# Optimization experiments

Measured on AMD Instinct MI355X. Metric: run time of the kernel, lower is better.

Reference implementation:

```python
"""Hybrid decoder trunk: DEPTH layers, each = pre-RMSNorm -> two parallel causal token mixers
(gated DeltaNet linear attention and a multi-scale causal pooling mixer) fed by one combined
input projection, merged with per-channel sigmoid gates and one output projection, residual add;
then pre-RMSNorm -> gated MLP with a causal depthwise convolution (ConvGLU style), residual add.
Final RMSNorm.

Input  x: (BATCH, SEQ, D_MODEL) float32
Output y: (BATCH, SEQ, D_MODEL)
"""
import jax, jax.numpy as jnp
from jax import lax
import numpy as np

D_MODEL = 2048
BATCH = 4
SEQ = 4096
DEPTH = 4

N_HEADS = 16
HEAD_DIM = 128
D_LIN = N_HEADS * HEAD_DIM
CONV_QKV = 4
CHUNK = 64
POOL_WINDOWS = (2, 4, 8, 16)
N_POOL_GROUPS = len(POOL_WINDOWS)
D_POOL = D_MODEL
POOL_GROUP_DIM = D_POOL // N_POOL_GROUPS
D_FF = 5632
CONV_FFN = 3
EPS = 1e-6
D_IN_PROJ = 4 * D_LIN + 2 * N_HEADS + D_POOL + 2 * D_MODEL


def rmsnorm(x, w):
    xf = x.astype(jnp.float32)
    y = xf * lax.rsqrt(jnp.mean(xf * xf, axis=-1, keepdims=True) + EPS)
    return (y * w.astype(jnp.float32)).astype(x.dtype)


def l2norm(x):
    xf = x.astype(jnp.float32)
    return xf * lax.rsqrt(jnp.sum(xf * xf, axis=-1, keepdims=True) + EPS)


def causal_dwconv(x, w):
    width = w.shape[0]
    seq = x.shape[1]
    xp = jnp.pad(x, ((0, 0), (width - 1, 0), (0, 0)))
    y = xp[:, 0:seq] * w[0]
    for j in range(1, width):
        y = y + xp[:, j:j + seq] * w[j]
    return y


def gated_delta_rule(q, k, v, g, beta):
    """Chunked gated delta rule.
    q, k: (B, S, H, Dk) (l2-normalised, q pre-scaled); v: (B, S, H, Dv); g: (B, S, H) log-decay;
    beta: (B, S, H). Recurrence: S_t = a_t S_{t-1} + beta_t k_t (v_t - a_t S_{t-1}^T k_t)^T,
    o_t = S_t^T q_t with a_t = exp(g_t). Returns (B, S, H, Dv) float32."""
    f32 = jnp.float32
    q, k, v, g, beta = (t.astype(f32) for t in (q, k, v, g, beta))
    bsz, seq, nh, dk = q.shape
    dv = v.shape[-1]
    pad = (-seq) % CHUNK
    if pad:
        q, k, v = (jnp.pad(t, ((0, 0), (0, pad), (0, 0), (0, 0))) for t in (q, k, v))
        g, beta = (jnp.pad(t, ((0, 0), (0, pad), (0, 0))) for t in (g, beta))
    n_chunks = (seq + pad) // CHUNK

    def to_chunks(t):
        return t.reshape(bsz, n_chunks, CHUNK, nh, t.shape[-1]).transpose(0, 3, 1, 2, 4)

    q, k, v = to_chunks(q), to_chunks(k), to_chunks(v)
    g = g.reshape(bsz, n_chunks, CHUNK, nh).transpose(0, 3, 1, 2)
    beta = beta.reshape(bsz, n_chunks, CHUNK, nh).transpose(0, 3, 1, 2)
    g = jnp.cumsum(g, axis=-1)

    tril = jnp.tril(jnp.ones((CHUNK, CHUNK), dtype=bool))
    strict = jnp.tril(jnp.ones((CHUNK, CHUNK), dtype=bool), k=-1)
    diff = g[..., :, None] - g[..., None, :]
    decay = jnp.exp(jnp.where(tril, diff, -jnp.inf))

    k_beta = k * beta[..., None]
    v_beta = v * beta[..., None]
    lmat = jnp.where(strict, jnp.einsum('bhnid,bhnjd->bhnij', k_beta, k) * decay, 0.0)
    amat = lmat + jnp.eye(CHUNK, dtype=f32)
    rhs = jnp.concatenate([v_beta, k_beta * jnp.exp(g)[..., None]], axis=-1)
    sol = lax.linalg.triangular_solve(amat, rhs, left_side=True, lower=True, unit_diagonal=True)
    u_val = sol[..., :dv]
    w_cum = sol[..., dv:]

    attn_intra = jnp.einsum('bhnid,bhnjd->bhnij', q, k) * decay
    q_decay = q * jnp.exp(g)[..., None]
    k_to_end = k * jnp.exp(g[..., -1:] - g)[..., None]
    chunk_decay = jnp.exp(g[..., -1])

    xs = tuple(jnp.moveaxis(t, 2, 0) for t in (u_val, w_cum, q_decay, attn_intra, k_to_end, chunk_decay))

    def step(state, inp):
        u_c, w_c, qd_c, at_c, ke_c, dec_c = inp
        v_new = u_c - jnp.einsum('bhcd,bhdv->bhcv', w_c, state)
        o_c = jnp.einsum('bhcd,bhdv->bhcv', qd_c, state) + jnp.einsum('bhij,bhjv->bhiv', at_c, v_new)
        state = state * dec_c[..., None, None] + jnp.einsum('bhcd,bhcv->bhdv', ke_c, v_new)
        return state, o_c

    state0 = jnp.zeros((bsz, nh, dk, dv), dtype=f32)
    _, o = lax.scan(step, state0, xs)
    o = o.transpose(1, 0, 3, 2, 4).reshape(bsz, n_chunks * CHUNK, nh, dv)
    return o[:, :seq]


def causal_multiscale_pool(u):
    """u: (B, S, G, Cg). Group g: trailing mean over the last POOL_WINDOWS[g] positions
    (fewer at the sequence start, padding excluded) minus the token itself. Cumulative-sum form."""
    seq = u.shape[1]
    uf = u.astype(jnp.float32)
    cs = jnp.pad(jnp.cumsum(uf, axis=1), ((0, 0), (1, 0), (0, 0), (0, 0)))
    t = jnp.arange(seq)
    outs = []
    for gi, win in enumerate(POOL_WINDOWS):
        hi = cs[:, 1:, gi]
        lo = cs[:, jnp.maximum(t + 1 - win, 0), gi]
        cnt = jnp.minimum(t + 1, win).astype(jnp.float32)
        outs.append((hi - lo) / cnt[None, :, None])
    pooled = jnp.stack(outs, axis=2)
    return (pooled - uf).astype(u.dtype)


def setup_inputs(seed: int = 0) -> dict:
    key = jax.random.key(seed)
    ks = jax.random.split(key, 20)
    f32 = jnp.float32

    def nrm(k, shape, scale):
        return jax.random.normal(k, shape, f32) * scale

    def gain(k, shape):
        return 1.0 + 0.02 * jax.random.normal(k, shape, f32)

    x = jax.random.normal(ks[0], (BATCH, SEQ, D_MODEL), f32)
    a_init = jax.random.uniform(ks[4], (DEPTH, N_HEADS), f32, 1.0, 16.0)
    dt = jnp.exp(jax.random.uniform(ks[5], (DEPTH, N_HEADS), f32, np.log(1e-3), np.log(1e-1)))
    dt_bias = dt + jnp.log(-jnp.expm1(-dt))
    return {
        "x": x,
        "norm_mix_w": gain(ks[1], (DEPTH, D_MODEL)),
        "w_in": nrm(ks[2], (DEPTH, D_MODEL, D_IN_PROJ), D_MODEL ** -0.5),
        "conv_qkv_w": nrm(ks[3], (DEPTH, CONV_QKV, 3 * D_LIN), CONV_QKV ** -0.5),
        "a_log": jnp.log(a_init),
        "dt_bias": dt_bias,
        "gdn_norm_w": gain(ks[6], (DEPTH, HEAD_DIM)),
        "pool_w": nrm(ks[7], (DEPTH, N_POOL_GROUPS, POOL_GROUP_DIM, POOL_GROUP_DIM), POOL_GROUP_DIM ** -0.5),
        "pool_scale": gain(ks[8], (DEPTH, D_POOL)),
        "w_out": nrm(ks[9], (DEPTH, D_MODEL, D_MODEL), D_MODEL ** -0.5),
        "norm_ffn_w": gain(ks[10], (DEPTH, D_MODEL)),
        "w_up": nrm(ks[11], (DEPTH, D_MODEL, 2 * D_FF), D_MODEL ** -0.5),
        "conv_ffn_w": nrm(ks[12], (DEPTH, CONV_FFN, D_FF), CONV_FFN ** -0.5),
        "conv_ffn_b": nrm(ks[13], (DEPTH, D_FF), 0.02),
        "w_down": nrm(ks[14], (DEPTH, D_FF, D_MODEL), D_FF ** -0.5),
        "norm_final_w": gain(ks[15], (D_MODEL,)),
    }


def reference(x, norm_mix_w, w_in, conv_qkv_w, a_log, dt_bias, gdn_norm_w, pool_w, pool_scale,
              w_out, norm_ffn_w, w_up, conv_ffn_w, conv_ffn_b, w_down, norm_final_w):
    bsz, seq, _ = x.shape
    splits = np.cumsum([D_LIN, D_LIN, D_LIN, D_LIN, N_HEADS, N_HEADS, D_POOL, D_MODEL]).tolist()
    for l in range(DEPTH):
        h = rmsnorm(x, norm_mix_w[l])
        proj = jnp.einsum('bsd,de->bse', h, w_in[l])
        q, k, v, z, b_raw, a_raw, p_in, g_a, g_b = jnp.split(proj, splits, axis=-1)

        qkv = jax.nn.silu(causal_dwconv(jnp.concatenate([q, k, v], axis=-1), conv_qkv_w[l]))
        q, k, v = jnp.split(qkv, 3, axis=-1)
        q = l2norm(q.reshape(bsz, seq, N_HEADS, HEAD_DIM)) * (HEAD_DIM ** -0.5)
        k = l2norm(k.reshape(bsz, seq, N_HEADS, HEAD_DIM))
        v = v.reshape(bsz, seq, N_HEADS, HEAD_DIM)
        beta = jax.nn.sigmoid(b_raw.astype(jnp.float32))
        g_log = -jnp.exp(a_log[l].astype(jnp.float32)) * jax.nn.softplus(
            a_raw.astype(jnp.float32) + dt_bias[l].astype(jnp.float32))
        o = gated_delta_rule(q, k, v, g_log, beta).astype(x.dtype)
        o = rmsnorm(o, gdn_norm_w[l]) * jax.nn.silu(z.reshape(bsz, seq, N_HEADS, HEAD_DIM))
        y_a = o.reshape(bsz, seq, D_LIN)

        pooled = causal_multiscale_pool(p_in.reshape(bsz, seq, N_POOL_GROUPS, POOL_GROUP_DIM))
        y_b = jnp.einsum('bsgc,gcd->bsgd', pooled, pool_w[l]).reshape(bsz, seq, D_POOL) * pool_scale[l]

        mixed = jax.nn.sigmoid(g_a) * y_a + jax.nn.sigmoid(g_b) * y_b
        x = x + jnp.einsum('bsd,de->bse', mixed, w_out[l])

        h = rmsnorm(x, norm_ffn_w[l])
        gate, up = jnp.split(jnp.einsum('bsd,df->bsf', h, w_up[l]), 2, axis=-1)
        gate = causal_dwconv(gate, conv_ffn_w[l]) + conv_ffn_b[l]
        x = x + jnp.einsum('bsf,fd->bsd', jax.nn.gelu(gate, approximate=False) * up, w_down[l])
    return rmsnorm(x, norm_final_w)
```

## Files before the change

kernel.hip:

```cpp
#include <hip/hip_runtime.h>
#include <cstdio>
#include <cstdint>

namespace pg8 {
#define PG8_LAS __attribute__((address_space(3)))
typedef unsigned short bf16_t;
typedef short bf16x8 __attribute__((ext_vector_type(8)));
typedef float f32x4 __attribute__((ext_vector_type(4)));
typedef unsigned u32x4 __attribute__((ext_vector_type(4)));
constexpr int BM = 256, BK = 64, HALF = 128, HTB = HALF * BK * 2  , STAGE_BYTES = 8 * HTB, NXCD = 8, WGM = 8;

__host__ __device__ __forceinline__ int lds_byte(int r, int c) { const int st = (r >> 4) * 2 + (c >> 5), rr = r & 15, cc = c & 31, ob = rr * 64 + cc * 2; return st * 1024 + (ob ^ (((ob >> 9) & 1) << 5)); }
__host__ __device__ __forceinline__ void stage_rc(int b, int& R, int& C) { const int st = b / 1024, sb = b % 1024, swz = sb ^ (((sb >> 9) & 1) << 5); R = (st >> 1) * 16 + swz / 64; C = (st & 1) * 32 + (swz % 64) / 2; }
__host__ __device__ __forceinline__ int perm32(int rho) { const int n = rho >> 4, i = rho & 15; return 8 * (i >> 2) + 4 * n + (i & 3); }

struct Unit { int pm, pn; };
struct Gemm { const bf16_t* A; const bf16_t* Bt; int M, N, K, lda, ldb, agrp; };

struct StaticOrder {
    int nM, nN, nwg, G, c;
    __host__ __device__ void init(int M, int N, int G_, int c_) { nM = M / BM; nN = N / BM; nwg = nM * nN; G = G_; c = c_; }
    __host__ __device__ bool next(int i, Unit& u) const {
        const long L = (long)i * G + c; if (L >= nwg) return false;
        int wgid = (int)L; { const int q = nwg / NXCD, r = nwg % NXCD, xcd = wgid % NXCD, off = wgid / NXCD; wgid = (xcd < r ? xcd * (q + 1) : r * (q + 1) + (xcd - r) * q) + off; }
        const int nig = WGM * nN, gid = wgid / nig, fm = gid * WGM, gsz = (nM - fm) < WGM ? (nM - fm) : WGM;
        u.pm = fm + ((wgid % nig) % gsz); u.pn = (wgid % nig) / gsz; return true;
    }
    __device__ __forceinline__ void a_ready(const Unit&) const {}
    __device__ __forceinline__ void done(const Unit&) const {}
};

__device__ __forceinline__ unsigned cvt_pk_bf16(float lo, float hi) { unsigned r; asm volatile("v_cvt_pk_bf16_f32 %0, %1, %2" : "=v"(r) : "v"(lo), "v"(hi)); return r; }
typedef float f32x2 __attribute__((ext_vector_type(2)));

__device__ __forceinline__ float ss_val(unsigned long long v) { return ((float)(unsigned)(v >> 32) * 4294967296.0f + (float)(unsigned)v) * (1.0f / 1048576.0f); }
struct EpiBf16 {
    static constexpr bool PERM = true, AFTER_DRAIN = false;
    bf16_t* O; int ldc; const unsigned long long* ss; float inv_nk, eps;
    __device__ __forceinline__ void operator()(const f32x4 (&acc)[2][2][4][2], const Unit& u, int wr, int wc, int fr, int fq) const {
        const int row0 = u.pm * BM + wr * 64 + fr; const int col0 = u.pn * BM + wc * 32 + 8 * fq;
#pragma unroll
        for (int ai = 0; ai < 2; ++ai)
#pragma unroll
            for (int m = 0; m < 4; ++m) { const int row = row0 + ai * HALF + m * 16; bf16_t* rowp = O + (size_t)row * ldc + col0;
                const float rs = ss ? __builtin_amdgcn_rsqf(ss_val(ss[row]) * inv_nk + eps) : 1.0f;
#pragma unroll
                for (int bj = 0; bj < 2; ++bj) { const f32x4 v0 = acc[ai][bj][m][0] * rs, v1 = acc[ai][bj][m][1] * rs;
                    u32x4 w; w.x = cvt_pk_bf16(v0[0], v0[1]); w.y = cvt_pk_bf16(v0[2], v0[3]); w.z = cvt_pk_bf16(v1[0], v1[1]); w.w = cvt_pk_bf16(v1[2], v1[3]);
                    *(u32x4*)(rowp + bj * HALF) = w; } }
    }
};
struct EpiResF32 {
    static constexpr bool PERM = false, AFTER_DRAIN = false;
    const float* base; float* out; bf16_t* xb; unsigned long long* ss; int ldc;
    __device__ __forceinline__ void operator()(const f32x4 (&acc)[2][2][4][2], const Unit& u, int wr, int wc, int fr, int fq) const {
        const int row0 = u.pm * BM + wr * 64 + fr, col0 = u.pn * BM + wc * 32 + 4 * fq;
        typedef unsigned u32x2 __attribute__((ext_vector_type(2)));
#pragma unroll
        for (int ai = 0; ai < 2; ++ai)
#pragma unroll
            for (int m = 0; m < 4; ++m) { const int row = row0 + ai * HALF + m * 16; const size_t off = (size_t)row * ldc + col0;
                f32x4 bs[2][2]; float q = 0.f;
#pragma unroll
                for (int bj = 0; bj < 2; ++bj)
#pragma unroll
                    for (int n = 0; n < 2; ++n) bs[bj][n] = *(const f32x4*)(base + off + bj * HALF + n * 16);
#pragma unroll
                for (int bj = 0; bj < 2; ++bj)
#pragma unroll
                    for (int n = 0; n < 2; ++n) { const f32x4 o = bs[bj][n] + acc[ai][bj][m][n]; *(f32x4*)(out + off + bj * HALF + n * 16) = o;
                        u32x2 w; w.x = cvt_pk_bf16(o[0], o[1]); w.y = cvt_pk_bf16(o[2], o[3]); *(u32x2*)(xb + off + bj * HALF + n * 16) = w;
                        q += (o[0] * o[0] + o[1] * o[1]) + (o[2] * o[2] + o[3] * o[3]); }
                q += __shfl_xor(q, 16); q += __shfl_xor(q, 32);
                if (fq == 0) __hip_atomic_fetch_add(ss + row, (unsigned long long)(q * 1048576.0f + 0.5f), __ATOMIC_RELAXED, __HIP_MEMORY_SCOPE_AGENT);
                asm volatile("" ::: "memory"); }
    }
};
__device__ __forceinline__ f32x2 gelu_pk(f32x2 v) {
    const f32x2 av = __builtin_elementwise_abs(v), d = av * 0.2316418882f + 1.0f;
    f32x2 t; t.x = __builtin_amdgcn_rcpf(d.x); t.y = __builtin_amdgcn_rcpf(d.y);
    f32x2 q = t * 0.5307027145f + (-0.7265760135f); q = q * t + 0.7107068705f; q = q * t + (-0.142248368f); q = q * t + 0.127414796f; q = q * t;
    const f32x2 s = (v * v) * (-0.72134752044f);
    f32x2 e; e.x = __builtin_amdgcn_exp2f(s.x); e.y = __builtin_amdgcn_exp2f(s.y);
    const f32x2 m = v * (q * e), r = v - m;
    f32x2 o; o.x = v.x < 0.f ? m.x : r.x; o.y = v.y < 0.f ? m.y : r.y; return o;
}
template <int N> __device__ __forceinline__ float row_ror(float x) { return __builtin_bit_cast(float, __builtin_amdgcn_update_dpp(0, __builtin_bit_cast(int, x), 0x120 + N, 0xf, 0xf, false)); }
struct EpiGlu {
    static constexpr bool PERM = true, AFTER_DRAIN = false;
    bf16_t* ACT; const float* cw; const float* cb; float* edge; PG8_LAS float* xb; int dff; const unsigned long long* ss; float inv_nk, eps;
    __device__ __forceinline__ void operator()(const f32x4 (&acc_)[2][2][4][2], const Unit& u, int wr, int wc, int fr, int fq) const {
        f32x4 acc[2][2][4][2];
#pragma unroll
        for (int ai = 0; ai < 2; ++ai)
#pragma unroll
            for (int m = 0; m < 4; ++m) { const float rs = __builtin_amdgcn_rsqf(ss_val(ss[u.pm * BM + ai * HALF + wr * 64 + m * 16 + fr]) * inv_nk + eps);
#pragma unroll
                for (int bj = 0; bj < 2; ++bj)
#pragma unroll
                    for (int n = 0; n < 2; ++n) acc[ai][bj][m][n] = acc_[ai][bj][m][n] * rs; }
        const int f0 = u.pn * 128 + wc * 32 + 8 * fq;
        if (fr >= 14) {
#pragma unroll
            for (int ai = 0; ai < 2; ++ai) { PG8_LAS f32x4* p = (PG8_LAS f32x4*)(xb + ((((wr * 2 + ai) * 4 + wc) * 2 + (fr - 14)) * 32 + 8 * fq)); p[0] = acc[ai][0][3][0]; p[1] = acc[ai][0][3][1]; }
        }
        asm volatile("s_waitcnt lgkmcnt(0)" ::: "memory"); __builtin_amdgcn_s_barrier(); asm volatile("" ::: "memory");
        f32x4 w0[2], w1[2], w2[2], bb[2];
#pragma unroll
        for (int n = 0; n < 2; ++n) { w0[n] = *(const f32x4*)(cw + f0 + 4 * n); w1[n] = *(const f32x4*)(cw + dff + f0 + 4 * n); w2[n] = *(const f32x4*)(cw + 2 * dff + f0 + 4 * n); bb[n] = *(const f32x4*)(cb + f0 + 4 * n); }
        const bool seq_start = (u.pm & 15) == 0;
#pragma unroll
        for (int ai = 0; ai < 2; ++ai) {
            f32x4 pr1[2], pr2[2];
            if (wr == 1 || ai == 1) { const int swr = (wr == 1) ? 0 : 1, sai = (wr == 1) ? ai : 0; const PG8_LAS f32x4* p = (const PG8_LAS f32x4*)(xb + ((((swr * 2 + sai) * 4 + wc) * 2) * 32 + 8 * fq));
                const f32x4 a0 = p[0], a1 = p[1], b0 = p[8], b1 = p[9]; pr1[0] = b0; pr1[1] = b1; pr2[0] = (fr == 0) ? a0 : b0; pr2[1] = (fr == 0) ? a1 : b1; }
            else { pr1[0] = pr1[1] = pr2[0] = pr2[1] = (f32x4){0.f, 0.f, 0.f, 0.f}; }
            const bool defer_blk = (ai == 0) && (wr == 0) && !seq_start;
#pragma unroll
            for (int m = 0; m < 4; ++m) {
                const int row = u.pm * BM + ai * HALF + wr * 64 + m * 16 + fr; u32x4 w;
#pragma unroll
                for (int n = 0; n < 2; ++n) { const f32x4 g = acc[ai][0][m][n], up = acc[ai][1][m][n]; f32x4 r1, r2, a;
                    r1[0] = row_ror<1>(g[0]); r1[1] = row_ror<1>(g[1]); r1[2] = row_ror<1>(g[2]); r1[3] = row_ror<1>(g[3]);
                    r2[0] = row_ror<2>(g[0]); r2[1] = row_ror<2>(g[1]); r2[2] = row_ror<2>(g[2]); r2[3] = row_ror<2>(g[3]);
#pragma unroll
                    for (int e = 0; e < 4; ++e) { const float p1 = (fr >= 1) ? r1[e] : pr1[n][e], p2 = (fr >= 2) ? r2[e] : pr2[n][e]; a[e] = w0[n][e] * p2 + w1[n][e] * p1 + w2[n][e] * g[e] + bb[n][e]; }
                    pr1[n] = r1; pr2[n] = r2;
                    const f32x2 x0 = gelu_pk((f32x2){a[0], a[1]}), x1 = gelu_pk((f32x2){a[2], a[3]});
                    const unsigned lo = cvt_pk_bf16(x0.x * up[0], x0.y * up[1]), hi = cvt_pk_bf16(x1.x * up[2], x1.y * up[3]);
                    if (n == 0) { w.x = lo; w.y = hi; } else { w.z = lo; w.w = hi; } }
                if (defer_blk && m == 0 && fr < 2) { float* eg = edge + ((size_t)((1 * 64 + u.pm) * 2 + fr)) * dff + f0; float* eu = edge + ((size_t)((2 * 64 + u.pm) * 2 + fr)) * dff + f0;
                    *(f32x4*)eg = acc[0][0][0][0]; *(f32x4*)(eg + 4) = acc[0][0][0][1]; *(f32x4*)eu = acc[0][1][0][0]; *(f32x4*)(eu + 4) = acc[0][1][0][1]; }
                else *(u32x4*)(ACT + (size_t)row * dff + f0) = w;
                if (ai == 1 && wr == 1 && m == 3 && fr >= 14) { float* el = edge + ((size_t)((0 * 64 + u.pm) * 2 + (fr - 14))) * dff + f0; *(f32x4*)el = acc[1][0][3][0]; *(f32x4*)(el + 4) = acc[1][0][3][1]; }
            }
        }
    }
};

template <class Epi, class Sched, bool ALIGN_EPI = false, bool SP2 = false>
__device__ __forceinline__ void gemm_phase(PG8_LAS unsigned char* lds, const Gemm g, const Sched& S, const Epi& E) {
    int tid_ = threadIdx.x; asm volatile("" : "+v"(tid_));
    const int tid = tid_, wid = __builtin_amdgcn_readfirstlane(tid >> 6), lane = tid & 63, wr = wid >> 2, wc = wid & 3, fr = lane & 15, fq = lane >> 4;
    const int K = g.K, nt = K / BK;
    unsigned voffA[2], voffB[2];
#pragma unroll
    for (int i = 0; i < 2; ++i) { int R, C; stage_rc(tid * 16 + i * 8192, R, C); const int Rb = Epi::PERM ? ((R & ~31) + perm32(R & 31)) : R;
        voffA[i] = (unsigned)(R * g.lda + C) * 2u; voffB[i] = (unsigned)(Rb * g.ldb + C) * 2u; }
    const size_t kstep = (size_t)(BK * 2);
    const size_t hsA = (size_t)HALF * g.lda * 2, hsB = (size_t)HALF * g.ldb * 2;
    const size_t tsA = 2 * hsA, tsB = 2 * hsB;
#define PG8_UA(u) ((const char*)g.A + (size_t)(u).pm * tsA + (g.agrp ? (size_t)((u).pn / g.agrp) * (size_t)K * 2 : (size_t)0))
#define PG8_UB(u) ((const char*)g.Bt + (size_t)(u).pn * tsB)
    const unsigned ldsw = (unsigned)wid * 1024u;
    const int aoff = lds_byte(wr * 64 + fr, fq * 8), boff = lds_byte(wc * 32 + fr, fq * 8);
#define PG8_SA(b, h) (((b) * 2 + (h)) * HTB)
#define PG8_SB(b, h) ((4 + (b) * 2 + (h)) * HTB)
#define PG8_STAGE(bufoff, gbase, voff) do { _Pragma("unroll") for (int _i = 0; _i < 2; ++_i) \
        __builtin_amdgcn_global_load_lds((const unsigned*)((const char*)(gbase) + (voff)[_i]), (PG8_LAS unsigned*)(lds + (bufoff) + ldsw + _i * 8192), 16, 0, 0); } while (0)
#define PG8_LDA(dst, b, h) do { _Pragma("unroll") for (int m = 0; m < 4; ++m) _Pragma("unroll") for (int k = 0; k < 2; ++k) dst[m][k] = *(const PG8_LAS bf16x8*)(lds + PG8_SA(b, h) + aoff + m * 2048 + k * 1024); } while (0)
#define PG8_LDB(dst, b, h) do { _Pragma("unroll") for (int n = 0; n < 2; ++n) _Pragma("unroll") for (int k = 0; k < 2; ++k) dst[n][k] = *(const PG8_LAS bf16x8*)(lds + PG8_SB(b, h) + boff + n * 2048 + k * 1024); } while (0)
#define PG8_MMA(ai, bj, At, Bt) do { __builtin_amdgcn_s_setprio(1); _Pragma("unroll") for (int m = 0; m < 4; ++m) _Pragma("unroll") for (int n = 0; n < 2; ++n) _Pragma("unroll") for (int k = 0; k < 2; ++k) \
        acc[ai][bj][m][n] = __builtin_amdgcn_mfma_f32_16x16x32_bf16(Bt[n][k], At[m][k], acc[ai][bj][m][n], 0, 0, 0); __builtin_amdgcn_s_setprio(0); } while (0)
#define PG8_WAIT_V(n) asm volatile("s_waitcnt vmcnt(" #n ")" ::: "memory")
#define PG8_WAIT_L(n) asm volatile("s_waitcnt lgkmcnt(" #n ")" ::: "memory")
#define PG8_BAR __builtin_amdgcn_s_barrier()
#define PG8_SCHED __builtin_amdgcn_sched_barrier(0)
    Unit cur, nxt; int ui = 0;
    if (!S.next(0, cur)) return;
    f32x4 acc[2][2][4][2];
#pragma unroll
    for (int a = 0; a < 2; ++a)
#pragma unroll
        for (int b = 0; b < 2; ++b)
#pragma unroll
            for (int m = 0; m < 4; ++m)
#pragma unroll
                for (int n = 0; n < 2; ++n) acc[a][b][m][n] = (f32x4){0.f, 0.f, 0.f, 0.f};
    bf16x8 At[4][2], B0[2][2], B1[2][2];
    const char* cA = PG8_UA(cur); const char* cB = PG8_UB(cur);
    S.a_ready(cur);
    if constexpr (SP2) {
        PG8_STAGE(PG8_SB(0, 0), cB, voffB); PG8_STAGE(PG8_SB(0, 1), cB + hsB, voffB); PG8_STAGE(PG8_SA(0, 0), cA, voffA); PG8_STAGE(PG8_SA(0, 1), cA + hsA, voffA);
        if (wr == 1) PG8_BAR;
        PG8_WAIT_V(2); PG8_BAR;
        PG8_STAGE(PG8_SB(1, 0), cB + kstep, voffB); PG8_STAGE(PG8_SA(1, 0), cA + kstep, voffA); PG8_STAGE(PG8_SB(1, 1), cB + hsB + kstep, voffB);
        PG8_WAIT_V(6); PG8_BAR;
    } else {
        PG8_STAGE(PG8_SB(0, 0), cB, voffB); PG8_STAGE(PG8_SA(0, 0), cA, voffA); PG8_STAGE(PG8_SB(0, 1), cB + hsB, voffB); PG8_STAGE(PG8_SA(0, 1), cA + hsA, voffA);
        if (wr == 1) PG8_BAR;
        PG8_WAIT_V(4); PG8_BAR;
        PG8_STAGE(PG8_SB(1, 0), cB + kstep, voffB); PG8_STAGE(PG8_SA(1, 0), cA + kstep, voffA); PG8_STAGE(PG8_SB(1, 1), cB + hsB + kstep, voffB);
        PG8_WAIT_V(6); PG8_BAR;
    }
    for (;;) {
        const bool has_next = S.next(ui + 1, nxt);
        const char* nA = has_next ? PG8_UA(nxt) : cA; const char* nB = has_next ? PG8_UB(nxt) : cB;
        for (int t = 0; t < nt; t += 2) {
            const bool last = (t == nt - 2);
            const char* a1 = cA + (size_t)(t + 1) * kstep;
            const char* a2 = last ? nA : cA + (size_t)(t + 2) * kstep; const char* b2 = last ? nB : cB + (size_t)(t + 2) * kstep;
            const char* a3 = a2 + kstep; const char* b3 = b2 + kstep;
            if (last && has_next) S.a_ready(nxt);
            if constexpr (SP2) {
            PG8_LDB(B0, 0, 0); PG8_LDB(B1, 0, 1); PG8_SCHED; PG8_LDA(At, 0, 0); PG8_STAGE(PG8_SA(1, 1), a1 + hsA, voffA);
            PG8_WAIT_V(8); PG8_WAIT_L(0); PG8_BAR; PG8_MMA(0, 0, At, B0); PG8_MMA(0, 1, At, B1); PG8_BAR; PG8_SCHED;
            PG8_LDA(At, 0, 1); PG8_STAGE(PG8_SB(0, 0), b2, voffB); PG8_STAGE(PG8_SB(0, 1), b2 + hsB, voffB); PG8_STAGE(PG8_SA(0, 0), a2, voffA);
            PG8_WAIT_V(8); PG8_WAIT_L(0); PG8_BAR; PG8_MMA(1, 0, At, B0); PG8_MMA(1, 1, At, B1); PG8_BAR; PG8_SCHED;
            PG8_LDB(B0, 1, 0); PG8_LDB(B1, 1, 1); PG8_SCHED; PG8_LDA(At, 1, 0); PG8_STAGE(PG8_SA(0, 1), a2 + hsA, voffA);
            PG8_WAIT_V(8); PG8_WAIT_L(0); PG8_BAR; PG8_MMA(0, 0, At, B0); PG8_MMA(0, 1, At, B1); PG8_BAR; PG8_SCHED;
            PG8_LDA(At, 1, 1); PG8_STAGE(PG8_SB(1, 0), b3, voffB); PG8_STAGE(PG8_SB(1, 1), b3 + hsB, voffB); PG8_STAGE(PG8_SA(1, 0), a3, voffA);
            PG8_WAIT_V(8); PG8_WAIT_L(0); PG8_BAR; PG8_MMA(1, 0, At, B0); PG8_MMA(1, 1, At, B1); PG8_BAR; PG8_SCHED;
            } else {
            PG8_LDB(B0, 0, 0); PG8_SCHED; PG8_LDA(At, 0, 0); PG8_STAGE(PG8_SA(1, 1), a1 + hsA, voffA);
            PG8_WAIT_L(8); PG8_BAR; PG8_WAIT_L(0); PG8_MMA(0, 0, At, B0); PG8_BAR; PG8_SCHED;
            PG8_LDB(B1, 0, 1); PG8_STAGE(PG8_SB(0, 0), b2, voffB);
            PG8_BAR; PG8_WAIT_L(0); PG8_MMA(0, 1, At, B1); PG8_BAR;
            PG8_LDA(At, 0, 1); PG8_STAGE(PG8_SA(0, 0), a2, voffA);
            PG8_BAR; PG8_WAIT_L(0); PG8_MMA(1, 0, At, B0); PG8_BAR; PG8_SCHED;
            PG8_STAGE(PG8_SB(0, 1), b2 + hsB, voffB);
            PG8_WAIT_V(6); PG8_BAR; PG8_MMA(1, 1, At, B1); PG8_BAR;
            PG8_LDB(B0, 1, 0); PG8_SCHED; PG8_LDA(At, 1, 0); PG8_STAGE(PG8_SA(0, 1), a2 + hsA, voffA);
            PG8_WAIT_L(8); PG8_BAR; PG8_WAIT_L(0); PG8_MMA(0, 0, At, B0); PG8_BAR; PG8_SCHED;
            PG8_LDB(B1, 1, 1); PG8_STAGE(PG8_SB(1, 0), b3, voffB);
            PG8_BAR; PG8_WAIT_L(0); PG8_MMA(0, 1, At, B1); PG8_BAR;
            PG8_LDA(At, 1, 1); PG8_STAGE(PG8_SA(1, 0), a3, voffA);
            PG8_BAR; PG8_WAIT_L(0); PG8_MMA(1, 0, At, B0); PG8_BAR; PG8_SCHED;
            PG8_STAGE(PG8_SB(1, 1), b3 + hsB, voffB);
            PG8_WAIT_V(6); PG8_BAR; PG8_MMA(1, 1, At, B1); PG8_BAR;
            }
        }
        if constexpr (ALIGN_EPI) { if (wr == 0) PG8_BAR; }
        if constexpr (!Epi::AFTER_DRAIN) { E(acc, cur, wr, wc, fr, fq); S.done(cur); }
        if (!has_next) break;
#pragma unroll
        for (int a = 0; a < 2; ++a)
#pragma unroll
            for (int b = 0; b < 2; ++b)
#pragma unroll
                for (int m = 0; m < 4; ++m)
#pragma unroll
                    for (int n = 0; n < 2; ++n) acc[a][b][m][n] = (f32x4){0.f, 0.f, 0.f, 0.f};
        cur = nxt; cA = nA; cB = nB; ++ui;
        if constexpr (ALIGN_EPI) { if (wr == 1) PG8_BAR; }
    }
    PG8_WAIT_V(0);
    if constexpr (!ALIGN_EPI) { if (wr == 0) PG8_BAR; }
    PG8_BAR;
    if constexpr (Epi::AFTER_DRAIN) { E.fused(acc, cur, wr, wc, fr, fq, lds, wid, lane); S.done(cur); }
#undef PG8_UA
#undef PG8_UB
#undef PG8_SA
#undef PG8_SB
#undef PG8_STAGE
#undef PG8_LDA
#undef PG8_LDB
#undef PG8_MMA
#undef PG8_WAIT_V
#undef PG8_WAIT_L
#undef PG8_BAR
#undef PG8_SCHED
}
}

typedef unsigned short bf16;
typedef short bf16x8 __attribute__((ext_vector_type(8)));
typedef float f32x4 __attribute__((ext_vector_type(4)));
typedef unsigned v4u __attribute__((ext_vector_type(4)));
typedef unsigned v2u __attribute__((ext_vector_type(2)));
typedef float f32x2_t __attribute__((ext_vector_type(2)));
#define LAS __attribute__((address_space(3)))
#define DI __device__ __forceinline__
constexpr int D = 2048, BATCH = 4, SEQ = 4096, DEPTH = 4, NH = 16, HD = 128, DFF = 5632;
constexpr int M = BATCH * SEQ;
constexpr int NPROJ = 14336;
constexpr int NIN = 14368;
constexpr int C_Q = 0, C_K = 2048, C_V = 4096, C_Z = 6144, C_P = 8192, C_GA = 10240, C_GB = 12288;
constexpr float EPS = 1e-6f;
constexpr int NWAVES = 8, NTHREADS = 512;

constexpr size_t MiB = 1u << 20;
constexpr size_t WS_CTL = 0;
constexpr size_t WS_WIN = 1 * MiB;
constexpr size_t WS_WOUT = 226 * MiB;
constexpr size_t WS_WUP = 258 * MiB;
constexpr size_t WS_WDN = 434 * MiB;
constexpr size_t WS_WPL = 522 * MiB;
constexpr size_t WS_H = 530 * MiB;

constexpr size_t WS_BA = 594 * MiB;
constexpr size_t WS_BETA = 596 * MiB;
constexpr size_t WS_G = 597 * MiB;
constexpr size_t WS_PROJ = 598 * MiB;
constexpr size_t WS_BIG2 = 1046 * MiB;
constexpr size_t WS_O = 1430 * MiB;
constexpr size_t WS_POOLED = 1558 * MiB;
constexpr size_t WS_YB = 1622 * MiB;
constexpr size_t WS_MIXED = 1686 * MiB;
constexpr size_t WS_EDGE = 1750 * MiB;
constexpr size_t WS_SS = 1760 * MiB;
constexpr size_t SS_BYTES = (size_t)9 * 16384 * 8;
constexpr size_t WS_END = 1762 * MiB;
static_assert(WS_WIN + (size_t)4 * NIN * D * 2 <= WS_WOUT && WS_WUP + (size_t)4 * 2 * DFF * D * 2 <= WS_WDN && WS_WDN + (size_t)4 * D * DFF * 2 <= WS_WPL, "ws map");
static_assert(WS_PROJ + (size_t)M * NPROJ * 2 <= WS_BIG2 && WS_BIG2 + (size_t)3 * M * D * 4 <= WS_O, "ws map");

struct Ctx { const float* in[16]; float* out; unsigned char* ws; };
typedef LAS const unsigned long long* PTab;
DI unsigned long long tab_ld(PTab T, int i) { const unsigned long long v = T[i]; const unsigned lo = __builtin_amdgcn_readfirstlane((unsigned)v), hi = __builtin_amdgcn_readfirstlane((unsigned)(v >> 32)); return ((unsigned long long)hi << 32) | lo; }
#define GAS __attribute__((address_space(1)))
DI const float* inp(PTab T, int i) { return (const float*)(const GAS float*)tab_ld(T, i); }
DI float* outp(PTab T) { return (float*)(GAS float*)tab_ld(T, 16); }
DI unsigned char* wsp(PTab T) { return (unsigned char*)(GAS unsigned char*)tab_ld(T, 17); }
enum { I_X = 0, I_NMW, I_WIN, I_CQW, I_ALOG, I_DTB, I_GNW, I_PW, I_PS, I_WOUT, I_NFW, I_WUP, I_CFW, I_CFB, I_WDN, I_NFIN };

DI int otid() { int t = threadIdx.x; asm volatile("" : "+v"(t)); return t; }
DI float bf2f(bf16 b) { return __uint_as_float(((unsigned)b) << 16); }
DI unsigned f2bf(float f) { unsigned u = __float_as_uint(f); return (u + 0x7fffu + ((u >> 16) & 1u)) >> 16; }
DI unsigned pk2(float lo, float hi) { return f2bf(lo) | (f2bf(hi) << 16); }
DI float lo16(unsigned w) { return __uint_as_float(w << 16); }
DI float hi16(unsigned w) { return __uint_as_float(w & 0xffff0000u); }
DI float wave_sum(float v) {
#pragma unroll
    for (int o = 1; o < 64; o <<= 1) v += __shfl_xor(v, o);
    return v;
}
DI float sigmoidf_(float x) { return 1.0f / (1.0f + expf(-x)); }
DI float siluf_(float x) { return x / (1.0f + expf(-x)); }
DI float softplusf_(float x) { return fmaxf(x, 0.f) + log1pf(expf(-fabsf(x))); }
DI float fexp(float x) { return __builtin_amdgcn_exp2f(x * 1.4426950408889634f); }
DI float frcp(float x) { return __builtin_amdgcn_rcpf(x); }
DI float frsq(float x) { return __builtin_amdgcn_rsqf(x); }
DI float fsigmoid(float x) { return frcp(1.0f + fexp(-x)); }
DI float fsilu(float x) { return x * frcp(1.0f + fexp(-x)); }
DI float gelu_erf(float x) { return 0.5f * x * (1.0f + erff(x * 0.70710678118654752f)); }

DI void transpose_item(const float* W, int ldw, int src_col0, int k0, bf16* WT, int K, int dst_row0, LAS float* scr, int lane, const float* ksc = nullptr) {
#pragma unroll 8
    for (int i = 0; i < 32; ++i) { const int kk = 2 * i + (lane >> 5); scr[kk * 33 + (lane & 31)] = W[(size_t)(k0 + kk) * ldw + src_col0 + (lane & 31)] * (ksc ? ksc[k0 + kk] : 1.0f); }
    asm volatile("s_waitcnt lgkmcnt(0)" ::: "memory");
    const int c = lane & 7;
#pragma unroll
    for (int j = 0; j < 4; ++j) { const int n = (lane >> 3) + 8 * j; const LAS float* s = scr + (8 * c) * 33 + n;
        v4u o; o.x = pk2(s[0 * 33], s[1 * 33]); o.y = pk2(s[2 * 33], s[3 * 33]); o.z = pk2(s[4 * 33], s[5 * 33]); o.w = pk2(s[6 * 33], s[7 * 33]);
        *(v4u*)(WT + (size_t)(dst_row0 + n) * K + k0 + 8 * c) = o; }
    asm volatile("s_waitcnt lgkmcnt(0)" ::: "memory");
}
constexpr int IT_IN = (D / 64) * (NIN / 32), IT_OUT = (D / 64) * (D / 32), IT_UP = (D / 64) * (2 * DFF / 32), IT_DN = (DFF / 64) * (D / 32), IT_PL = 4 * (512 / 64) * (512 / 32);
constexpr int IT_LAYER = IT_IN + IT_OUT + IT_UP + IT_DN + IT_PL;
DI void ph_convert(PTab T, LAS unsigned char* lds) {
    const int tid = otid(), lane = tid & 63, wave = __builtin_amdgcn_readfirstlane(tid >> 6), gw = blockIdx.x * NWAVES + wave, ngw = gridDim.x * NWAVES; (void)lane; (void)gw; (void)ngw;
    unsigned char* const ws = wsp(T); (void)ws;
    LAS float* scr = (LAS float*)(lds + wave * 16384);
    for (int it = gw; it < DEPTH * IT_LAYER; it += ngw) {
        const int l = it / IT_LAYER; int r = it % IT_LAYER;
        if (r < IT_IN) { const int nblk = NIN / 32, kb = r / nblk, nb = r % nblk; const int n0 = 32 * nb;
            const int sc = n0 < 8192 ? n0 : (n0 < NPROJ ? n0 + 32 : 8192 + (n0 - NPROJ));
            transpose_item(inp(T, I_WIN) + (size_t)l * D * NIN, NIN, sc, 64 * kb, (bf16*)(ws + WS_WIN) + (size_t)l * NIN * D, D, n0, scr, lane, inp(T, I_NMW) + l * D); continue; }
        r -= IT_IN;
        if (r < IT_OUT) { const int nblk = D / 32, kb = r / nblk, nb = r % nblk;
            transpose_item(inp(T, I_WOUT) + (size_t)l * D * D, D, 32 * nb, 64 * kb, (bf16*)(ws + WS_WOUT) + (size_t)l * D * D, D, 32 * nb, scr, lane); continue; }
        r -= IT_OUT;
        if (r < IT_UP) { const int nblk = 2 * DFF / 32, kb = r / nblk, nb = r % nblk;
            const int n0 = 32 * nb, sc = ((n0 >> 7) & 1) * DFF + 128 * (n0 >> 8) + (n0 & 127);
            transpose_item(inp(T, I_WUP) + (size_t)l * D * 2 * DFF, 2 * DFF, sc, 64 * kb, (bf16*)(ws + WS_WUP) + (size_t)l * 2 * DFF * D, D, n0, scr, lane, inp(T, I_NFW) + l * D); continue; }
        r -= IT_UP;
        if (r < IT_DN) { const int nblk = D / 32, kb = r / nblk, nb = r % nblk;
            transpose_item(inp(T, I_WDN) + (size_t)l * DFF * D, D, 32 * nb, 64 * kb, (bf16*)(ws + WS_WDN) + (size_t)l * D * DFF, DFF, 32 * nb, scr, lane); continue; }
        r -= IT_DN;
        { const int g = r / 128, rr = r % 128, kb = rr / 16, nb = rr % 16;
            transpose_item(inp(T, I_PW) + (size_t)(l * 4 + g) * 512 * 512, 512, 32 * nb, 64 * kb, (bf16*)(ws + WS_WPL) + (size_t)l * D * 512, 512, g * 512 + 32 * nb, scr, lane); }
    }
    { const float* x = inp(T, I_X); bf16* xb = (bf16*)(ws + WS_H); unsigned long long* ss = (unsigned long long*)(ws + WS_SS);
      for (int m = gw; m < M; m += ngw) { const f32x4* xr = (const f32x4*)(x + (size_t)m * D) + lane; f32x4 v[8]; float s = 0.f;
#pragma unroll
          for (int j = 0; j < 8; ++j) { v[j] = xr[64 * j]; s += (v[j].x * v[j].x + v[j].y * v[j].y) + (v[j].z * v[j].z + v[j].w * v[j].w); }
          s = wave_sum(s); v2u* o = (v2u*)(xb + (size_t)m * D) + lane;
#pragma unroll
          for (int j = 0; j < 8; ++j) { v2u p; p.x = pk2(v[j].x, v[j].y); p.y = pk2(v[j].z, v[j].w); o[64 * j] = p; }
          if (lane == 0) ss[m] = (unsigned long long)(s * 1048576.0f + 0.5f); } }
}

DI void ph_rmsnorm_bf16(const float* x, const float* w, bf16* out) {
    const int tid = otid(), lane = tid & 63, wave = __builtin_amdgcn_readfirstlane(tid >> 6), gw = blockIdx.x * NWAVES + wave, ngw = gridDim.x * NWAVES;
    for (int m = gw; m < M; m += ngw) {
        const f32x4* xr = (const f32x4*)(x + (size_t)m * D) + lane; f32x4 v[8]; float s = 0.f;
#pragma unroll
        for (int j = 0; j < 8; ++j) { v[j] = xr[64 * j]; s += (v[j].x * v[j].x + v[j].y * v[j].y) + (v[j].z * v[j].z + v[j].w * v[j].w); }
        const float rstd = 1.0f / sqrtf(wave_sum(s) * (1.0f / D) + EPS);
        v2u* o = (v2u*)(out + (size_t)m * D) + lane;
#pragma unroll
        for (int j = 0; j < 8; ++j) { const f32x4 ww = ((const f32x4*)w)[lane + 64 * j]; v2u p; p.x = pk2(v[j].x * rstd * ww.x, v[j].y * rstd * ww.y); p.y = pk2(v[j].z * rstd * ww.z, v[j].w * rstd * ww.w); o[64 * j] = p; }
    }
}
DI void ph_final_norm(float* x, const float* w, const unsigned long long* ss) {
    const int tid = otid();
    for (size_t e = (size_t)blockIdx.x * NTHREADS + tid; e < (size_t)M * D / 4; e += (size_t)gridDim.x * NTHREADS) {
        const int m = (int)(e >> 9), c4 = (int)(e & 511); const float rs = frsq(pg8::ss_val(ss[m]) * (1.0f / D) + EPS);
        const f32x4 v = ((const f32x4*)x)[e], ww = ((const f32x4*)w)[c4]; ((f32x4*)x)[e] = (f32x4){v.x * rs * ww.x, v.y * rs * ww.y, v.z * rs * ww.z, v.w * rs * ww.w}; }
}
DI void ph_ba(PTab T, int l, const unsigned long long* ss) {
    const int tid = otid(), lane = tid & 63, wave = __builtin_amdgcn_readfirstlane(tid >> 6), gw = blockIdx.x * NWAVES + wave, ngw = gridDim.x * NWAVES; (void)lane; (void)gw; (void)ngw;
    unsigned char* const ws = wsp(T); (void)ws;
    const bf16* H = (const bf16*)(ws + WS_H); const bf16* Wt = (const bf16*)(ws + WS_WIN) + ((size_t)l * NIN + NPROJ) * D; float* BA = (float*)(ws + WS_BA);
    const int r = lane & 15, g = lane >> 4;
    for (int wt = gw; wt < M / 16; wt += ngw) {
        const bf16* ap = H + (size_t)(wt * 16 + r) * D + 8 * g; const bf16* b0p = Wt + (size_t)r * D + 8 * g; const bf16* b1p = Wt + (size_t)(16 + r) * D + 8 * g;
        f32x4 acc0 = {0.f, 0.f, 0.f, 0.f}, acc1 = {0.f, 0.f, 0.f, 0.f};
#pragma unroll 4
        for (int k0 = 0; k0 < D; k0 += 32) { const bf16x8 a = *(const bf16x8*)(ap + k0), b0 = *(const bf16x8*)(b0p + k0), b1 = *(const bf16x8*)(b1p + k0);
            acc0 = __builtin_amdgcn_mfma_f32_16x16x32_bf16(a, b0, acc0, 0, 0, 0); acc1 = __builtin_amdgcn_mfma_f32_16x16x32_bf16(a, b1, acc1, 0, 0, 0); }
#pragma unroll
        for (int j = 0; j < 4; ++j) { const int row = wt * 16 + 4 * g + j; const float rs = frsq(pg8::ss_val(ss[row]) * (1.0f / D) + EPS); float* o = BA + (size_t)row * 32; o[r] = acc0[j] * rs; o[16 + r] = acc1[j] * rs; }
    }
}

DI void ph_qkvconv_naive(PTab T, int l) {
    const int tid = otid(), lane = tid & 63, wave = __builtin_amdgcn_readfirstlane(tid >> 6), gw = blockIdx.x * NWAVES + wave, ngw = gridDim.x * NWAVES; (void)lane; (void)gw; (void)ngw;
    unsigned char* const ws = wsp(T); (void)ws;
    const bf16* P = (const bf16*)(ws + WS_PROJ); const float* cw = inp(T, I_CQW) + (size_t)l * 4 * 3 * D;
    float* QN = (float*)(ws + WS_BIG2); float* KN = QN + (size_t)M * D; float* VN = KN + (size_t)M * D;
    for (int task = gw; task < M * NH; task += ngw) {
        const int m = task >> 4, hh = task & 15, t = m & (SEQ - 1);
#pragma unroll
        for (int sec = 0; sec < 3; ++sec) {
            const int col = sec * D + hh * HD + 2 * lane; float a0 = 0.f, a1 = 0.f;
#pragma unroll
            for (int j = 0; j < 4; ++j) { const int tt = t - 3 + j; if (tt >= 0) { const unsigned w = *(const unsigned*)(P + (size_t)(m - 3 + j) * NPROJ + col);
                    a0 += cw[(size_t)j * 3 * D + col] * lo16(w); a1 += cw[(size_t)j * 3 * D + col + 1] * hi16(w); } }
            a0 = siluf_(a0); a1 = siluf_(a1);
            float* dst = (sec == 0 ? QN : sec == 1 ? KN : VN) + (size_t)m * D + hh * HD + 2 * lane;
            if (sec < 2) { const float ss = wave_sum(a0 * a0 + a1 * a1); float sc = 1.0f / sqrtf(ss + EPS); if (sec == 0) sc *= 0.08838834764831845f; a0 *= sc; a1 *= sc; }
            dst[0] = a0; dst[1] = a1;
        }
        if (lane == 0) { const float* ba = (const float*)(ws + WS_BA) + (size_t)m * 32;
            ((float*)(ws + WS_BETA))[(size_t)m * 16 + hh] = sigmoidf_(ba[hh]);
            ((float*)(ws + WS_G))[(size_t)m * 16 + hh] = -expf(inp(T, I_ALOG)[l * NH + hh]) * softplusf_(ba[16 + hh] + inp(T, I_DTB)[l * NH + hh]); }
    }
}
DI void ph_gdn_naive(PTab T, LAS unsigned char* lds) {
    const int tid = otid(), unit0 = blockIdx.x, nunits_stride = gridDim.x;
    unsigned char* const ws = wsp(T);
    const float* QN = (const float*)(ws + WS_BIG2); const float* KN = QN + (size_t)M * D; const float* VN = KN + (size_t)M * D;
    const float* BETA = (const float*)(ws + WS_BETA); const float* G = (const float*)(ws + WS_G); float* O = (float*)(ws + WS_O);
    constexpr int TB = 16;
    LAS float* kl = (LAS float*)lds;
    LAS float* ql = kl + TB * 144;
    LAS float* vl = ql + TB * 144;
    LAS float* bl = vl + TB * 128;
    const int j = tid >> 2, p = tid & 3;
    for (int u = unit0; u < BATCH * NH; u += nunits_stride) {
        const int b = u >> 4, hh = u & 15; float S[32];
#pragma unroll
        for (int i = 0; i < 32; ++i) S[i] = 0.f;
        for (int t0 = 0; t0 < SEQ; t0 += TB) {
            __syncthreads();
            for (int e = tid; e < TB * 128; e += NTHREADS) { const int tt = e >> 7, cc = e & 127; const size_t gi = (size_t)(b * SEQ + t0 + tt) * D + hh * HD + cc;
                kl[tt * 144 + (cc >> 5) * 36 + (cc & 31)] = KN[gi]; ql[tt * 144 + (cc >> 5) * 36 + (cc & 31)] = QN[gi]; vl[tt * 128 + cc] = VN[gi]; }
            if (tid < TB) { const size_t gi = (size_t)(b * SEQ + t0 + tid) * 16 + hh; bl[tid * 2] = BETA[gi]; bl[tid * 2 + 1] = expf(G[gi]); }
            __syncthreads();
            for (int tt = 0; tt < TB; ++tt) {
                const float beta = bl[tt * 2], a = bl[tt * 2 + 1]; const LAS float* kp = kl + tt * 144 + p * 36; const LAS float* qp = ql + tt * 144 + p * 36;
                float kk[32]; float d = 0.f;
#pragma unroll
                for (int i = 0; i < 32; ++i) { kk[i] = kp[i]; d += S[i] * kk[i]; }
                d += __shfl_xor(d, 1); d += __shfl_xor(d, 2);
                const float vn = beta * (vl[tt * 128 + j] - a * d); float oo = 0.f;
#pragma unroll
                for (int i = 0; i < 32; ++i) { S[i] = a * S[i] + kk[i] * vn; oo += S[i] * qp[i]; }
                oo += __shfl_xor(oo, 1); oo += __shfl_xor(oo, 2);
                if (p == 0) O[(size_t)(b * SEQ + t0 + tt) * D + hh * HD + j] = oo;
            }
        }
    }
}
template <int WIN> DI void pooled_run(const bf16* P, bf16* PO, int m0, int col) {
    float r0[WIN], r1[WIN], s0 = 0.f, s1 = 0.f; const int t0 = m0 & (SEQ - 1);
#pragma unroll
    for (int j = 0; j < WIN; ++j) { const unsigned w = (t0 - WIN + j >= 0) ? *(const unsigned*)(P + (size_t)(m0 - WIN + j) * NPROJ + col) : 0u; r0[j] = lo16(w); r1[j] = hi16(w); s0 += r0[j]; s1 += r1[j]; }
    for (int base = 0; base < 128; base += WIN) {
        unsigned w[WIN];
#pragma unroll
        for (int j = 0; j < WIN; ++j) w[j] = *(const unsigned*)(P + (size_t)(m0 + base + j) * NPROJ + col);
#pragma unroll
        for (int j = 0; j < WIN; ++j) { const float x0 = lo16(w[j]), x1 = hi16(w[j]); s0 += x0 - r0[j]; s1 += x1 - r1[j]; r0[j] = x0; r1[j] = x1;
            const int t = t0 + base + j; const float inv = frcp((float)((t + 1) < WIN ? (t + 1) : WIN));
            *(unsigned*)(PO + (size_t)(m0 + base + j) * D + col) = pk2(s0 * inv - x0, s1 * inv - x1); }
    }
}
DI void ph_pooled(PTab T) {
    unsigned char* const ws = wsp(T); const bf16* P = (const bf16*)(ws + WS_PROJ) + C_P; bf16* PO = (bf16*)(ws + WS_POOLED);
    const int tid = otid();
    for (int e = blockIdx.x * NTHREADS + tid; e < (M / 128) * (D / 2); e += gridDim.x * NTHREADS) {
        const int c2 = e & 1023, rb = e >> 10, col = 2 * c2, gi = c2 >> 8, m0 = rb * 128;
        if (gi == 0) pooled_run<2>(P, PO, m0, col); else if (gi == 1) pooled_run<4>(P, PO, m0, col); else if (gi == 2) pooled_run<8>(P, PO, m0, col); else pooled_run<16>(P, PO, m0, col);
    }
}
DI void ph_mix(PTab T, int l) {
    const int tid = otid(), lane = tid & 63, wave = __builtin_amdgcn_readfirstlane(tid >> 6), gw = blockIdx.x * NWAVES + wave, ngw = gridDim.x * NWAVES;
    unsigned char* const ws = wsp(T);
    const bf16* P = (const bf16*)(ws + WS_PROJ); const float* O = (const float*)(ws + WS_O); const bf16* YB = (const bf16*)(ws + WS_YB); bf16* MX = (bf16*)(ws + WS_MIXED);
    const float gn0 = inp(T, I_GNW)[l * HD + 2 * lane], gn1 = inp(T, I_GNW)[l * HD + 2 * lane + 1]; const float* ps = inp(T, I_PS) + l * D;
    for (int m = gw; m < M; m += ngw) {
#pragma unroll
        for (int half = 0; half < 2; ++half) {
            f32x2_t o[8]; unsigned z[8], ga[8], gb[8], yb[8]; f32x2_t sc[8];
#pragma unroll
            for (int i = 0; i < 8; ++i) { const int col = (half * 8 + i) * HD + 2 * lane; o[i] = *(const f32x2_t*)(O + (size_t)m * D + col); z[i] = *(const unsigned*)(P + (size_t)m * NPROJ + C_Z + col);
                ga[i] = *(const unsigned*)(P + (size_t)m * NPROJ + C_GA + col); gb[i] = *(const unsigned*)(P + (size_t)m * NPROJ + C_GB + col); yb[i] = *(const unsigned*)(YB + (size_t)m * D + col); sc[i] = *(const f32x2_t*)(ps + col); }
#pragma unroll
            for (int i = 0; i < 8; ++i) { const int col = (half * 8 + i) * HD + 2 * lane;
                const float rstd = frsq(wave_sum(o[i].x * o[i].x + o[i].y * o[i].y) * (1.0f / HD) + EPS);
                const float ya0 = o[i].x * rstd * gn0 * fsilu(lo16(z[i])), ya1 = o[i].y * rstd * gn1 * fsilu(hi16(z[i]));
                const float r0 = fsigmoid(lo16(ga[i])) * ya0 + fsigmoid(lo16(gb[i])) * lo16(yb[i]) * sc[i].x, r1 = fsigmoid(hi16(ga[i])) * ya1 + fsigmoid(hi16(gb[i])) * hi16(yb[i]) * sc[i].y;
                *(unsigned*)(MX + (size_t)m * D + col) = pk2(r0, r1); }
        }
    }
}
DI void ph_glu_fix(PTab T, int l) {
    unsigned char* const ws = wsp(T); const float* edge = (const float*)(ws + WS_EDGE); bf16* ACT = (bf16*)(ws + WS_BIG2);
    const float* cw = inp(T, I_CFW) + (size_t)l * 3 * DFF; const float* cb = inp(T, I_CFB) + (size_t)l * DFF;
    const int tid = otid();
    for (int e = blockIdx.x * NTHREADS + tid; e < 64 * DFF; e += gridDim.x * NTHREADS) {
        const int pm = e / DFF, f = e % DFF; if ((pm & 15) == 0) continue;
        const float gm2 = edge[((size_t)((0 * 64 + pm - 1) * 2 + 0)) * DFF + f], gm1 = edge[((size_t)((0 * 64 + pm - 1) * 2 + 1)) * DFF + f];
        const float g0 = edge[((size_t)((1 * 64 + pm) * 2 + 0)) * DFF + f], g1 = edge[((size_t)((1 * 64 + pm) * 2 + 1)) * DFF + f];
        const float u0 = edge[((size_t)((2 * 64 + pm) * 2 + 0)) * DFF + f], u1 = edge[((size_t)((2 * 64 + pm) * 2 + 1)) * DFF + f];
        const float w0 = cw[f], w1 = cw[DFF + f], w2 = cw[2 * DFF + f], bb = cb[f];
        ACT[(size_t)(pm * 256) * DFF + f] = (bf16)f2bf(gelu_erf(w0 * gm2 + w1 * gm1 + w2 * g0 + bb) * u0);
        ACT[(size_t)(pm * 256 + 1) * DFF + f] = (bf16)f2bf(gelu_erf(w0 * gm1 + w1 * g0 + w2 * g1 + bb) * u1);
    }
}
typedef float f32x16 __attribute__((ext_vector_type(16)));
typedef __bf16 bf16x2_t __attribute__((ext_vector_type(2)));
DI unsigned cvtpk(float lo, float hi) { const f32x2_t v = {lo, hi}; const bf16x2_t b = __builtin_convertvector(v, bf16x2_t); return __builtin_bit_cast(unsigned, b); }
DI bf16x8 mk8(float a0, float a1, float a2, float a3, float a4, float a5, float a6, float a7) { v4u p; p.x = cvtpk(a0, a1); p.y = cvtpk(a2, a3); p.z = cvtpk(a4, a5); p.w = cvtpk(a6, a7); return __builtin_bit_cast(bf16x8, p); }
#define MFMA32(a, b, c) __builtin_amdgcn_mfma_f32_32x32x16_bf16((a), (b), (c), 0, 0, 0)
#define PACK_STEP(x, s) mk8((x)[8 * (s)], (x)[8 * (s) + 1], (x)[8 * (s) + 2], (x)[8 * (s) + 3], (x)[8 * (s) + 4], (x)[8 * (s) + 5], (x)[8 * (s) + 6], (x)[8 * (s) + 7])
DI f32x16 zero16() { f32x16 z; for (int i = 0; i < 16; ++i) z[i] = 0.f; return z; }
DI bf16x8 frag_row(const LAS float* p) { const f32x4 a = *(const LAS f32x4*)p, b = *(const LAS f32x4*)(p + 4); return mk8(a.x, a.y, a.z, a.w, b.x, b.y, b.z, b.w); }
DI bf16x8 frag_row_s(const LAS float* p, const LAS float* f) { const f32x4 a = *(const LAS f32x4*)p, b = *(const LAS f32x4*)(p + 4), fa = *(const LAS f32x4*)f, fb = *(const LAS f32x4*)(f + 4);
    return mk8(a.x * fa.x, a.y * fa.y, a.z * fa.z, a.w * fa.w, b.x * fb.x, b.y * fb.y, b.z * fb.z, b.w * fb.w); }
DI bf16x8 frag_col(const LAS float* p, int stride) { return mk8(p[0], p[stride], p[2 * stride], p[3 * stride], p[4 * stride], p[5 * stride], p[6 * stride], p[7 * stride]); }

constexpr int OFF_WT = 0, OFF_QDT = 16384, OFF_ATT = 32768, OFF_KE = 38912, OFF_U = 55296, SHARED_BYTES = 55296, UNIT_BYTES = 88064;
constexpr int NUNITS = BATCH * NH * (SEQ / 64);
static_assert((size_t)NUNITS * UNIT_BYTES <= 384 * MiB, "gdn image fits its region");
constexpr int QS = 132, LS = 68;
constexpr int L_QN = 0, L_KN = 64 * QS * 4, L_VN = 2 * 64 * QS * 4, L_LM = 3 * 64 * QS * 4, L_TM = L_LM + 64 * LS * 4, L_VEC = L_TM + 64 * LS * 4;
static_assert(L_VEC + 5 * 256 <= 143360, "chunk-local LDS map");

DI void gdn_chunk_unit(PTab T, int l, LAS unsigned char* lds, int unit) {
    const int tid = otid(), lane = tid & 63, w = __builtin_amdgcn_readfirstlane(tid >> 6), c = lane & 31, h = lane >> 5;
    unsigned char* const ws = wsp(T);
    const int bh = unit >> 6, n = unit & 63, b = bh >> 4, hh = bh & 15, m0 = b * SEQ + n * 64;
    LAS float* QN = (LAS float*)(lds + L_QN); LAS float* KN = (LAS float*)(lds + L_KN); LAS float* VN = (LAS float*)(lds + L_VN);
    LAS float* LM = (LAS float*)(lds + L_LM); LAS float* TM = (LAS float*)(lds + L_TM);
    LAS float* VG = (LAS float*)(lds + L_VEC); LAS float* VBETA = VG + 64; LAS float* VEG = VG + 128; LAS float* VEKE = VG + 192; LAS float* VBEG = VG + 256;
    unsigned char* const ub = ws + WS_BIG2 + (size_t)unit * UNIT_BYTES;
    {
        const bf16* P = (const bf16*)(ws + WS_PROJ) + (size_t)hh * HD + 2 * lane; const float* cw = inp(T, I_CQW) + (size_t)l * 4 * 3 * D + hh * HD + 2 * lane;
#pragma unroll
        for (int sec = 0; sec < 3; ++sec) {
            unsigned raw[11];
#pragma unroll
            for (int i = 0; i < 11; ++i) { const int rr = 8 * w - 3 + i; raw[i] = (n * 64 + rr >= 0) ? *(const unsigned*)(P + (size_t)(m0 + rr) * NPROJ + sec * D) : 0u; }
            float w0[4], w1[4];
#pragma unroll
            for (int j = 0; j < 4; ++j) { w0[j] = cw[(size_t)j * 3 * D + sec * D]; w1[j] = cw[(size_t)j * 3 * D + sec * D + 1]; }
            LAS float* dst = (sec == 0 ? QN : sec == 1 ? KN : VN) + 2 * lane;
#pragma unroll
            for (int r = 0; r < 8; ++r) {
                float a0 = 0.f, a1 = 0.f;
#pragma unroll
                for (int j = 0; j < 4; ++j) { a0 += w0[j] * lo16(raw[r + j]); a1 += w1[j] * hi16(raw[r + j]); }
                a0 = fsilu(a0); a1 = fsilu(a1);
                if (sec < 2) { const float ss = wave_sum(a0 * a0 + a1 * a1); float sc = frsq(ss + EPS); if (sec == 0) sc *= 0.08838834764831845f; a0 *= sc; a1 *= sc; }
                *(LAS f32x2_t*)(dst + (8 * w + r) * QS) = (f32x2_t){a0, a1};
            }
        }
        if (w == 0) {
            const float* ba = (const float*)(ws + WS_BA) + (size_t)(m0 + lane) * 32;
            const float beta = sigmoidf_(ba[hh]); const float g = -expf(inp(T, I_ALOG)[l * NH + hh]) * softplusf_(ba[16 + hh] + inp(T, I_DTB)[l * NH + hh]);
            float G = g;
#pragma unroll
            for (int o = 1; o < 64; o <<= 1) { const float t = __shfl_up(G, o); if (lane >= o) G += t; }
            const float G63 = __shfl(G, 63); const float eg = expf(G);
            VG[lane] = G; VBETA[lane] = beta; VEG[lane] = eg; VEKE[lane] = expf(G63 - G); VBEG[lane] = beta * eg;
            if (lane == 63) ((float*)(ws + WS_BETA))[unit] = eg;
        }
    }
    __syncthreads();
    if (w < 3) {
        const int ti = (w == 0) ? 0 : 1, tj = (w == 2) ? 1 : 0;
        f32x16 acc = zero16();
#pragma unroll
        for (int ks = 0; ks < 8; ++ks) acc = MFMA32(frag_row(KN + (32 * ti + c) * QS + 16 * ks + 8 * h), frag_row(KN + (32 * tj + c) * QS + 16 * ks + 8 * h), acc);
        const int jp = 32 * tj + c; const float Gj = VG[jp];
#pragma unroll
        for (int g4 = 0; g4 < 4; ++g4) { const int ip0 = 32 * ti + 8 * g4 + 4 * h; const f32x4 Gi = *(const LAS f32x4*)(VG + ip0), Bi = *(const LAS f32x4*)(VBETA + ip0);
#pragma unroll
            for (int q = 0; q < 4; ++q) { const int ip = ip0 + q; LM[ip * LS + jp] = (ip > jp) ? Bi[q] * acc[4 * g4 + q] * fexp(Gi[q] - Gj) : 0.f; } }
    }
    __syncthreads();
    if (w == 0) {
        const int blk = h; const LAS float* Lp = LM + (32 * blk) * LS + 32 * blk; float t[32];
#pragma unroll
        for (int ii = 0; ii < 32; ++ii) {
            float a = (c == ii) ? 1.f : 0.f;
#pragma unroll
            for (int j4 = 0; j4 < (ii + 3) / 4; ++j4) { const f32x4 lv = *(const LAS f32x4*)(Lp + ii * LS + 4 * j4);
#pragma unroll
                for (int q = 0; q < 4; ++q) if (4 * j4 + q < ii) a -= lv[q] * t[4 * j4 + q]; }
            t[ii] = a;
        }
#pragma unroll
        for (int ii = 0; ii < 32; ++ii) TM[(32 * blk + ii) * LS + 32 * blk + c] = t[ii];
        asm volatile("s_waitcnt lgkmcnt(0)" ::: "memory");
        f32x16 x = zero16();
#pragma unroll
        for (int ks = 0; ks < 2; ++ks) x = MFMA32(frag_row(LM + (32 + c) * LS + 16 * ks + 8 * h), frag_col(TM + (16 * ks + 8 * h) * LS + c, LS), x);
        f32x16 y = zero16();
#pragma unroll
        for (int s = 0; s < 2; ++s) { const LAS float* tp = TM + (32 + c) * LS + 32 + 16 * s + 4 * h; const f32x4 a = *(const LAS f32x4*)tp, bq = *(const LAS f32x4*)(tp + 8);
            y = MFMA32(mk8(a.x, a.y, a.z, a.w, bq.x, bq.y, bq.z, bq.w), PACK_STEP(x, s), y); }
#pragma unroll
        for (int g4 = 0; g4 < 4; ++g4)
#pragma unroll
            for (int q = 0; q < 4; ++q) TM[(32 + 8 * g4 + 4 * h + q) * LS + c] = -y[4 * g4 + q];
    } else if (w < 4) {
        const int tj = (w == 3) ? 1 : 0, ti = (w == 1) ? 0 : 1, t3 = w - 1;
        f32x16 acc = zero16();
#pragma unroll
        for (int ks = 0; ks < 8; ++ks) acc = MFMA32(frag_row(KN + (32 * tj + c) * QS + 16 * ks + 8 * h), frag_row(QN + (32 * ti + c) * QS + 16 * ks + 8 * h), acc);
        const int ip = 32 * ti + c; const float Gi = VG[ip];
#pragma unroll
        for (int g4 = 0; g4 < 4; ++g4) { const int jp0 = 32 * tj + 8 * g4 + 4 * h; const f32x4 Gj = *(const LAS f32x4*)(VG + jp0);
#pragma unroll
            for (int q = 0; q < 4; ++q) acc[4 * g4 + q] = (ip >= jp0 + q) ? acc[4 * g4 + q] * fexp(Gi - Gj[q]) : 0.f; }
        *(bf16x8*)(ub + OFF_ATT + (t3 * 2 + 0) * 1024 + lane * 16) = PACK_STEP(acc, 0);
        *(bf16x8*)(ub + OFF_ATT + (t3 * 2 + 1) * 1024 + lane * 16) = PACK_STEP(acc, 1);
    } else if (w < 6) {
        const int ti = w - 4; const float e = VEG[32 * ti + c];
#pragma unroll
        for (int d = 0; d < 4; ++d)
#pragma unroll
            for (int s = 0; s < 2; ++s) { const LAS float* p = QN + (32 * ti + c) * QS + 32 * d + 16 * s + 4 * h; const f32x4 a = *(const LAS f32x4*)p, bq = *(const LAS f32x4*)(p + 8);
                *(bf16x8*)(ub + OFF_QDT + ((d * 2 + ti) * 2 + s) * 1024 + lane * 16) = mk8(a.x * e, a.y * e, a.z * e, a.w * e, bq.x * e, bq.y * e, bq.z * e, bq.w * e); }
    } else {
        const int tj = w - 6;
#pragma unroll
        for (int s = 0; s < 2; ++s) { const int tok0 = 32 * tj + 16 * s + 4 * h; const f32x4 fa = *(const LAS f32x4*)(VEKE + tok0), fb = *(const LAS f32x4*)(VEKE + tok0 + 8);
#pragma unroll
            for (int d = 0; d < 4; ++d) { const LAS float* p = KN + tok0 * QS + 32 * d + c;
                *(bf16x8*)(ub + OFF_KE + ((d * 2 + tj) * 2 + s) * 1024 + lane * 16) = mk8(p[0] * fa.x, p[QS] * fa.y, p[2 * QS] * fa.z, p[3 * QS] * fa.w, p[8 * QS] * fb.x, p[9 * QS] * fb.y, p[10 * QS] * fb.z, p[11 * QS] * fb.w); } }
    }
    __syncthreads();
    {
        const int d = w >> 1, ti = w & 1; f32x16 acc = zero16();
#pragma unroll
        for (int ks = 0; ks < 4; ++ks) if (ks < 2 || ti == 1)
            acc = MFMA32(frag_col(KN + (16 * ks + 8 * h) * QS + 32 * d + c, QS), frag_row_s(TM + (32 * ti + c) * LS + 16 * ks + 8 * h, VBEG + 16 * ks + 8 * h), acc);
#pragma unroll
        for (int i = 0; i < 16; ++i) acc[i] = -acc[i];
        *(bf16x8*)(ub + OFF_WT + ((d * 2 + ti) * 2 + 0) * 1024 + lane * 16) = PACK_STEP(acc, 0);
        *(bf16x8*)(ub + OFF_WT + ((d * 2 + ti) * 2 + 1) * 1024 + lane * 16) = PACK_STEP(acc, 1);
    }
    {
        const int vt = w >> 1, ti = 1 - (w & 1); f32x16 acc = zero16();
#pragma unroll
        for (int ks = 0; ks < 4; ++ks) if (ks < 2 || ti == 1)
            acc = MFMA32(frag_row_s(TM + (32 * ti + c) * LS + 16 * ks + 8 * h, VBETA + 16 * ks + 8 * h), frag_col(VN + (16 * ks + 8 * h) * QS + 32 * vt + c, QS), acc);
        f32x4* up = (f32x4*)(ub + OFF_U + (ti * 4 + vt) * 4096 + lane * 64);
#pragma unroll
        for (int g4 = 0; g4 < 4; ++g4) up[g4] = (f32x4){acc[4 * g4], acc[4 * g4 + 1], acc[4 * g4 + 2], acc[4 * g4 + 3]};
    }
    __syncthreads();
}
DI void ph_gdn_chunks(PTab T, int l, LAS unsigned char* lds) {
    for (int unit = blockIdx.x; unit < NUNITS; unit += gridDim.x) gdn_chunk_unit(T, l, lds, unit);
}

#define SCAN_BAR() do { asm volatile("" ::: "memory"); __builtin_amdgcn_s_barrier(); asm volatile("" ::: "memory"); } while (0)
DI void ph_gdn_scan(PTab T, LAS unsigned char* lds, int bh) {
    const int tid = otid(), lane = tid & 63, w = __builtin_amdgcn_readfirstlane(tid >> 6), c = lane & 31, h = lane >> 5;
    unsigned char* const ws = wsp(T);
    const unsigned char* const gb = ws + WS_BIG2 + (size_t)bh * 64 * UNIT_BYTES;
    if (w >= 4) {
        for (int f = w - 4; f < 54; f += 4) __builtin_amdgcn_global_load_lds((const unsigned*)(gb + f * 1024 + lane * 16), (LAS unsigned*)(lds + f * 1024), 16, 0, 0);
        asm volatile("s_waitcnt vmcnt(0)" ::: "memory"); SCAN_BAR();
        for (int n = 0; n < 64; ++n) {
            if (n + 1 < 64) { const unsigned char* src = gb + (size_t)(n + 1) * UNIT_BYTES; LAS unsigned char* dst = lds + ((n + 1) & 1) * SHARED_BYTES;
                for (int f = w - 4; f < 54; f += 4) __builtin_amdgcn_global_load_lds((const unsigned*)(src + f * 1024 + lane * 16), (LAS unsigned*)(dst + f * 1024), 16, 0, 0); }
            asm volatile("s_waitcnt vmcnt(0)" ::: "memory"); SCAN_BAR();
        }
        return;
    }
    const float decv = ((const float*)(ws + WS_BETA))[bh * 64 + lane];
    const int b = bh >> 4, hh = bh & 15;
    float* const Ob = (float*)(ws + WS_O) + (size_t)b * SEQ * D + hh * HD + 32 * w;
    const int loff = 4 * h * D + c;
    const unsigned char* const ubase = gb + OFF_U + w * 4096 + lane * 64;
    f32x16 S[4], P0, P1;
#pragma unroll
    for (int d = 0; d < 4; ++d) S[d] = zero16();
    { const f32x4* up = (const f32x4*)ubase; const f32x4* up1 = (const f32x4*)(ubase + 4 * 4096);
#pragma unroll
      for (int g4 = 0; g4 < 4; ++g4) { const f32x4 a = up[g4], bq = up1[g4];
#pragma unroll
          for (int q = 0; q < 4; ++q) { P0[4 * g4 + q] = a[q]; P1[4 * g4 + q] = bq[q]; } } }
    asm volatile("s_waitcnt vmcnt(0)" ::: "memory"); SCAN_BAR();
    for (int n = 0; n < 64; ++n) {
        const LAS unsigned char* buf = lds + (n & 1) * SHARED_BYTES;
        const float dec0 = __shfl(decv, n);
        f32x16 O0 = zero16(), O1 = zero16();
#define FR(off, idx) (*(const LAS bf16x8*)(buf + (off) + (idx) * 1024 + lane * 16))
#pragma unroll
        for (int d = 0; d < 4; ++d)
#pragma unroll
            for (int s = 0; s < 2; ++s) { const bf16x8 sb = PACK_STEP(S[d], s);
                P0 = MFMA32(FR(OFF_WT, (d * 2 + 0) * 2 + s), sb, P0); P1 = MFMA32(FR(OFF_WT, (d * 2 + 1) * 2 + s), sb, P1);
                O0 = MFMA32(FR(OFF_QDT, (d * 2 + 0) * 2 + s), sb, O0); O1 = MFMA32(FR(OFF_QDT, (d * 2 + 1) * 2 + s), sb, O1); asm volatile("" ::: "memory"); }
        float dec = dec0; asm volatile("" : "+v"(dec) : "v"(P0[15]), "v"(P1[15]));
        const bf16x8 v00 = PACK_STEP(P0, 0), v01 = PACK_STEP(P0, 1), v10 = PACK_STEP(P1, 0), v11 = PACK_STEP(P1, 1);
        f32x16 U0, U1;
        { const int nn = (n + 1 < 64) ? n + 1 : n;
          const f32x4* up = (const f32x4*)(ubase + (size_t)nn * UNIT_BYTES); const f32x4* up1 = (const f32x4*)(ubase + (size_t)nn * UNIT_BYTES + 4 * 4096);
#pragma unroll
          for (int g4 = 0; g4 < 4; ++g4) { const f32x4 a = up[g4], bq = up1[g4];
#pragma unroll
              for (int q = 0; q < 4; ++q) { U0[4 * g4 + q] = a[q]; U1[4 * g4 + q] = bq[q]; } } }
#pragma unroll
        for (int d = 0; d < 4; ++d) {
#pragma unroll
            for (int i = 0; i < 16; ++i) S[d][i] *= dec;
            S[d] = MFMA32(FR(OFF_KE, (d * 2 + 0) * 2 + 0), v00, S[d]); S[d] = MFMA32(FR(OFF_KE, (d * 2 + 0) * 2 + 1), v01, S[d]);
            S[d] = MFMA32(FR(OFF_KE, (d * 2 + 1) * 2 + 0), v10, S[d]); S[d] = MFMA32(FR(OFF_KE, (d * 2 + 1) * 2 + 1), v11, S[d]);
            asm volatile("" ::: "memory");
        }
        O0 = MFMA32(FR(OFF_ATT, 0), v00, O0); O0 = MFMA32(FR(OFF_ATT, 1), v01, O0);
        O1 = MFMA32(FR(OFF_ATT, 2), v00, O1); O1 = MFMA32(FR(OFF_ATT, 3), v01, O1);
        O1 = MFMA32(FR(OFF_ATT, 4), v10, O1); O1 = MFMA32(FR(OFF_ATT, 5), v11, O1);
#undef FR
        float* const ob = Ob + (size_t)(n * 64) * D;
#pragma unroll
        for (int g4 = 0; g4 < 4; ++g4)
#pragma unroll
            for (int q = 0; q < 4; ++q) { float* r0 = ob + (size_t)(8 * g4 + q) * D; r0[loff] = O0[4 * g4 + q]; r0[32 * D + loff] = O1[4 * g4 + q]; }
        P0 = U0; P1 = U1;
        asm volatile("s_waitcnt lgkmcnt(0)" ::: "memory"); SCAN_BAR();
    }
}
#define XB_TMO      128
#define XB_XCNT(j)  (256  + 64 * (j))
#define XB_XSUB(j)  (1280 + 64 * (j))
#define XB_XGEN(j)  (2304 + 64 * (j))
#define XB_TOP      3328
#define XB_TOPGEN   3392
#define XCD_BAR_WORDS 3456
#define XB_SPIN_CAP (1u << 18)

__device__ __forceinline__ unsigned xb_ld(unsigned* p)              { return __hip_atomic_load(p, __ATOMIC_RELAXED, __HIP_MEMORY_SCOPE_AGENT); }
__device__ __forceinline__ unsigned xb_add(unsigned* p, unsigned v) { return __hip_atomic_fetch_add(p, v, __ATOMIC_RELAXED, __HIP_MEMORY_SCOPE_AGENT); }
__device__ __forceinline__ unsigned xb_xcc_id() { return (unsigned)__builtin_amdgcn_s_getreg((3 << 11) | 20) & 0xFu; }
#define XB_SPIN(cond, bar) do { unsigned _sp = 0; while (cond) { __builtin_amdgcn_s_sleep(1); \
    if ((++_sp & 255u) == 0u) { if (xb_ld(&(bar)[XB_TMO])) break; if (_sp > XB_SPIN_CAP) { atomicAdd(&(bar)[XB_TMO], 1u); break; } } } } while (0)

struct XcdBarrier {
    unsigned* bar; unsigned x;
    volatile LAS unsigned* st;
};

__device__ __forceinline__ XcdBarrier xcd_barrier_post(unsigned* bar, volatile LAS unsigned* st) {
    XcdBarrier b; b.bar = bar; b.x = xb_xcc_id(); b.st = st;
    if (threadIdx.x == 0) (void)xb_add(&bar[XB_XCNT(b.x)], 1u);
    return b;
}
__device__ __forceinline__ void xcd_barrier_complete(unsigned* bar, unsigned x, unsigned& nloc, unsigned& nx) {
    const unsigned G = gridDim.x * gridDim.y * gridDim.z;
    unsigned sum, cnt, mine, sp = 0u;
    for (;;) {
        sum = 0u; cnt = 0u; mine = 0u;
#pragma unroll
        for (unsigned j = 0; j < 16; ++j) { const unsigned c = xb_ld(&bar[XB_XCNT(j)]); sum += c; cnt += (c > 0u) ? 1u : 0u; mine = (j == x) ? c : mine; }
        if (sum == G) break;
        __builtin_amdgcn_s_sleep(1);
        if ((++sp & 255u) == 0u) { if (xb_ld(&bar[XB_TMO])) break; if (sp > XB_SPIN_CAP) { atomicAdd(&bar[XB_TMO], 1u); break; } }
    }
    nloc = mine > 0u ? mine : 1u; nx = cnt > 0u ? cnt : 1u;
}

__device__ __forceinline__ void xcd_barrier(const XcdBarrier& b) {
    asm volatile("s_waitcnt vmcnt(0)" ::: "memory");
    __syncthreads();
    if (threadIdx.x == 0) {
        unsigned* bar = b.bar;
        __builtin_amdgcn_s_waitcnt(0);
        unsigned nloc = b.st[0], nx = b.st[1];
        if (nloc == 0u) { xcd_barrier_complete(bar, b.x, nloc, nx); b.st[0] = nloc; b.st[1] = nx; }
        const unsigned old = xb_add(&bar[XB_XSUB(b.x)], 1u);
        const unsigned gen = old / nloc;
        if (old + 1u == (gen + 1u) * nloc) {
            __builtin_amdgcn_fence(__ATOMIC_RELEASE, "agent");
            asm volatile("s_waitcnt vmcnt(0)" ::: "memory");
            const unsigned og = xb_add(&bar[XB_TOP], 1u);
            const unsigned tg = og / nx;
            if (og + 1u == (tg + 1u) * nx) xb_add(&bar[XB_TOPGEN], 1u);
            else XB_SPIN(xb_ld(&bar[XB_TOPGEN]) == tg, bar);
            __builtin_amdgcn_fence(__ATOMIC_ACQUIRE, "agent");
            xb_add(&bar[XB_XGEN(b.x)], 1u);
            asm volatile("s_waitcnt vmcnt(0)" ::: "memory");
        } else {
            XB_SPIN(xb_ld(&bar[XB_XGEN(b.x)]) == gen, bar);
            __builtin_amdgcn_fence(__ATOMIC_ACQUIRE, "agent");
            asm volatile("s_waitcnt vmcnt(0)" ::: "memory");
        }
    }
    __syncthreads();
}
constexpr int RING_BYTES = 131072;
constexpr int MISC_OFF = 143360;
constexpr int LDS_BYTES = 147456;
constexpr int CW_BAR = 4096;
constexpr size_t CTL_ZERO_BYTES = 1 * MiB;

#ifndef REP_EW
#define REP_EW 1
#endif
#ifndef REP_CHUNK
#define REP_CHUNK 1
#endif
#ifndef REP_SCAN
#define REP_SCAN 1
#endif
#ifndef REP_CONV
#define REP_CONV 1
#endif
#define GRID_BAR() xcd_barrier(bar)
#define WSB(off) ((bf16*)(wsp(T) + (off)))
#define SSP(k) ((unsigned long long*)(wsp(T) + WS_SS) + (size_t)(k) * M)
#define OPQ(x) opq_s((int)(x))
DI int opq_s(int x) { asm volatile("" : "+s"(x)); return x; }
template <int l> DI void layer_body(PTab T, LAS unsigned char* lds, const XcdBarrier& bar) {
        ph_ba(T, l, SSP(2 * l));
        { pg8::Gemm g{WSB(WS_H), WSB(WS_WIN) + (size_t)l * NIN * D, M, NPROJ, D, D, D, 0};
          pg8::StaticOrder S; S.init(M, NPROJ, OPQ(gridDim.x), OPQ(blockIdx.x)); pg8::EpiBf16 E{WSB(WS_PROJ), NPROJ, SSP(2 * l), 1.0f / D, EPS};
          pg8::gemm_phase<pg8::EpiBf16, pg8::StaticOrder, true, true>(lds, g, S, E); }
        GRID_BAR();
        for (int rep_ = 0; rep_ < REP_CHUNK; ++rep_) {
            ph_gdn_chunks(T, l, lds);
        }
        for (int rep_ = 0; rep_ < REP_EW; ++rep_) {
            ph_pooled(T);
        }
        GRID_BAR();
        if (blockIdx.x < BATCH * NH) { for (int rep_ = 0; rep_ < REP_SCAN; ++rep_) { if (rep_) __syncthreads(); ph_gdn_scan(T, lds, blockIdx.x); } }
        else { pg8::Gemm g{WSB(WS_POOLED), WSB(WS_WPL) + (size_t)l * D * 512, M, D, 512, D, 512, 2};
          pg8::StaticOrder S; S.init(M, D, OPQ(gridDim.x) - BATCH * NH, OPQ(blockIdx.x) - BATCH * NH); pg8::EpiBf16 E{WSB(WS_YB), D, nullptr, 0.f, 0.f};
          pg8::gemm_phase<pg8::EpiBf16, pg8::StaticOrder, true, true>(lds, g, S, E); }
        GRID_BAR();
        for (int rep_ = 0; rep_ < REP_EW; ++rep_) {
            ph_mix(T, l);
        }
        GRID_BAR();
        { pg8::Gemm g{WSB(WS_MIXED), WSB(WS_WOUT) + (size_t)l * D * D, M, D, D, D, D, 0};
          pg8::StaticOrder S; S.init(M, D, OPQ(gridDim.x), OPQ(blockIdx.x)); pg8::EpiResF32 E{l == 0 ? inp(T, I_X) : outp(T), outp(T), WSB(WS_H), SSP(2 * l + 1), D};
          pg8::gemm_phase<pg8::EpiResF32, pg8::StaticOrder, true, true>(lds, g, S, E); }
        GRID_BAR();
        { pg8::Gemm g{WSB(WS_H), WSB(WS_WUP) + (size_t)l * 2 * DFF * D, M, 2 * DFF, D, D, D, 0};
          pg8::StaticOrder S; S.init(M, 2 * DFF, OPQ(gridDim.x), OPQ(blockIdx.x));
          pg8::EpiGlu E{WSB(WS_BIG2), inp(T, I_CFW) + (size_t)l * 3 * DFF, inp(T, I_CFB) + (size_t)l * DFF, (float*)(wsp(T) + WS_EDGE), (LAS float*)(lds + RING_BYTES), DFF, SSP(2 * l + 1), 1.0f / D, EPS};
          pg8::gemm_phase<pg8::EpiGlu, pg8::StaticOrder, true, true>(lds, g, S, E); }
        GRID_BAR();
        ph_glu_fix(T, l);
        GRID_BAR();
        { pg8::Gemm g{WSB(WS_BIG2), WSB(WS_WDN) + (size_t)l * D * DFF, M, D, DFF, DFF, DFF, 0};
          pg8::StaticOrder S; S.init(M, D, OPQ(gridDim.x), OPQ(blockIdx.x)); pg8::EpiResF32 E{outp(T), outp(T), WSB(WS_H), SSP(2 * l + 2), D};
          pg8::gemm_phase<pg8::EpiResF32, pg8::StaticOrder, true, true>(lds, g, S, E); }
        GRID_BAR();
}
constexpr int TAB_OFF = MISC_OFF + 256;
__global__ void __launch_bounds__(NTHREADS, 2) mega_fwd(Ctx c) {
    extern __shared__ __attribute__((aligned(16))) unsigned char lds_raw[];
    LAS unsigned char* lds = (LAS unsigned char*)lds_raw;
    for (int u = threadIdx.x; u < (LDS_BYTES - MISC_OFF) / 4; u += NTHREADS) ((LAS unsigned*)(lds + MISC_OFF))[u] = 0u;
    __syncthreads();
    if (threadIdx.x < 16) ((LAS unsigned long long*)(lds + TAB_OFF))[threadIdx.x] = (unsigned long long)c.in[threadIdx.x];
    if (threadIdx.x == 16) ((LAS unsigned long long*)(lds + TAB_OFF))[16] = (unsigned long long)c.out;
    if (threadIdx.x == 17) ((LAS unsigned long long*)(lds + TAB_OFF))[17] = (unsigned long long)c.ws;
    __syncthreads();
    const PTab T = (PTab)(lds + TAB_OFF);
    XcdBarrier bar = xcd_barrier_post((unsigned*)(wsp(T) + WS_CTL) + CW_BAR, (volatile LAS unsigned*)(lds + MISC_OFF) + 8);

    for (int rep_ = 0; rep_ < REP_CONV; ++rep_) ph_convert(T, lds);
    GRID_BAR();
    layer_body<0>(T, lds, bar); layer_body<1>(T, lds, bar); layer_body<2>(T, lds, bar); layer_body<3>(T, lds, bar);
    const bool poison = __hip_atomic_load((unsigned*)(wsp(T) + WS_CTL) + CW_BAR + XB_TMO, __ATOMIC_RELAXED, __HIP_MEMORY_SCOPE_AGENT) != 0u;
    ph_final_norm(outp(T), inp(T, I_NFIN), SSP(8));
    if (poison) { asm volatile("s_waitcnt vmcnt(0)" ::: "memory"); float* X = outp(T); const float q = __builtin_nanf(""); for (size_t e = (size_t)blockIdx.x * NTHREADS + threadIdx.x; e < (size_t)M * D; e += (size_t)gridDim.x * NTHREADS) X[e] = q; }
#undef GRID_BAR
#undef WSB
}

extern "C" void kernel_launch(void* const* d_in, const int* in_sizes, int n_in, void* d_out, int out_size, void* d_ws, size_t ws_size, hipStream_t stream) {
    static int grid = 0;
    if (grid == 0) {
        if (n_in != 16 || out_size != M * D || ws_size < WS_END) { fprintf(stderr, "kernel_launch: unexpected shapes (n_in %d, out %d, ws %zu)\n", n_in, out_size, ws_size); grid = -1; return; }
        int dev = 0, cus = 0, per_cu = 0;
        if (hipGetDevice(&dev) != hipSuccess || hipDeviceGetAttribute(&cus, hipDeviceAttributeMultiprocessorCount, dev) != hipSuccess) { grid = -1; return; }
        if (hipFuncSetAttribute((const void*)mega_fwd, hipFuncAttributeMaxDynamicSharedMemorySize, LDS_BYTES) != hipSuccess) { fprintf(stderr, "kernel_launch: hipFuncSetAttribute failed\n"); grid = -1; return; }
        if (hipOccupancyMaxActiveBlocksPerMultiprocessor(&per_cu, (const void*)mega_fwd, NTHREADS, LDS_BYTES) != hipSuccess || per_cu < 1) fprintf(stderr, "kernel_launch: occupancy query says %d\n", per_cu);
        (void)hipGetLastError();
        grid = cus;
    }
    if (grid < 0) return;
    if (hipMemsetAsync((char*)d_ws + WS_CTL, 0, CTL_ZERO_BYTES, stream) != hipSuccess) return;
    if (hipMemsetAsync((char*)d_ws + WS_SS, 0, SS_BYTES, stream) != hipSuccess) return;
    Ctx c{};
    for (int i = 0; i < 16; ++i) c.in[i] = (const float*)d_in[i];
    c.out = (float*)d_out; c.ws = (unsigned char*)d_ws;
    hipLaunchKernelGGL(mega_fwd, dim3(grid), dim3(NTHREADS), LDS_BYTES, stream, c);
}
```

Measured before the change: 11.07 ms.

## Replace deferred-RMSNorm sum-of-squares fusion with explicit norm passes; restructure GDN output

Result: faster. 10.45 ms (-5.7%).

```diff
diff --git a/kernel.hip b/kernel.hip
--- a/kernel.hip
+++ b/kernel.hip
@@ -33,34 +33,31 @@
 __device__ __forceinline__ unsigned cvt_pk_bf16(float lo, float hi) { unsigned r; asm volatile("v_cvt_pk_bf16_f32 %0, %1, %2" : "=v"(r) : "v"(lo), "v"(hi)); return r; }
 typedef float f32x2 __attribute__((ext_vector_type(2)));
 
-__device__ __forceinline__ float ss_val(unsigned long long v) { return ((float)(unsigned)(v >> 32) * 4294967296.0f + (float)(unsigned)v) * (1.0f / 1048576.0f); }
 struct EpiBf16 {
     static constexpr bool PERM = true, AFTER_DRAIN = false;
-    bf16_t* O; int ldc; const unsigned long long* ss; float inv_nk, eps;
+    bf16_t* O; int ldc;
     __device__ __forceinline__ void operator()(const f32x4 (&acc)[2][2][4][2], const Unit& u, int wr, int wc, int fr, int fq) const {
         const int row0 = u.pm * BM + wr * 64 + fr; const int col0 = u.pn * BM + wc * 32 + 8 * fq;
 #pragma unroll
         for (int ai = 0; ai < 2; ++ai)
 #pragma unroll
-            for (int m = 0; m < 4; ++m) { const int row = row0 + ai * HALF + m * 16; bf16_t* rowp = O + (size_t)row * ldc + col0;
-                const float rs = ss ? __builtin_amdgcn_rsqf(ss_val(ss[row]) * inv_nk + eps) : 1.0f;
-#pragma unroll
-                for (int bj = 0; bj < 2; ++bj) { const f32x4 v0 = acc[ai][bj][m][0] * rs, v1 = acc[ai][bj][m][1] * rs;
+            for (int m = 0; m < 4; ++m) { bf16_t* rowp = O + (size_t)(row0 + ai * HALF + m * 16) * ldc + col0;
+#pragma unroll
+                for (int bj = 0; bj < 2; ++bj) { const f32x4 v0 = acc[ai][bj][m][0], v1 = acc[ai][bj][m][1];
                     u32x4 w; w.x = cvt_pk_bf16(v0[0], v0[1]); w.y = cvt_pk_bf16(v0[2], v0[3]); w.z = cvt_pk_bf16(v1[0], v1[1]); w.w = cvt_pk_bf16(v1[2], v1[3]);
                     *(u32x4*)(rowp + bj * HALF) = w; } }
     }
 };
 struct EpiResF32 {
     static constexpr bool PERM = false, AFTER_DRAIN = false;
-    const float* base; float* out; bf16_t* xb; unsigned long long* ss; int ldc;
+    const float* base; float* out; int ldc;
     __device__ __forceinline__ void operator()(const f32x4 (&acc)[2][2][4][2], const Unit& u, int wr, int wc, int fr, int fq) const {
         const int row0 = u.pm * BM + wr * 64 + fr, col0 = u.pn * BM + wc * 32 + 4 * fq;
-        typedef unsigned u32x2 __attribute__((ext_vector_type(2)));
 #pragma unroll
         for (int ai = 0; ai < 2; ++ai)
 #pragma unroll
-            for (int m = 0; m < 4; ++m) { const int row = row0 + ai * HALF + m * 16; const size_t off = (size_t)row * ldc + col0;
-                f32x4 bs[2][2]; float q = 0.f;
+            for (int m = 0; m < 4; ++m) { const size_t off = (size_t)(row0 + ai * HALF + m * 16) * ldc + col0;
+                f32x4 bs[2][2];
 #pragma unroll
                 for (int bj = 0; bj < 2; ++bj)
 #pragma unroll
@@ -68,14 +65,11 @@
 #pragma unroll
                 for (int bj = 0; bj < 2; ++bj)
 #pragma unroll
-                    for (int n = 0; n < 2; ++n) { const f32x4 o = bs[bj][n] + acc[ai][bj][m][n]; *(f32x4*)(out + off + bj * HALF + n * 16) = o;
-                        u32x2 w; w.x = cvt_pk_bf16(o[0], o[1]); w.y = cvt_pk_bf16(o[2], o[3]); *(u32x2*)(xb + off + bj * HALF + n * 16) = w;
-                        q += (o[0] * o[0] + o[1] * o[1]) + (o[2] * o[2] + o[3] * o[3]); }
-                q += __shfl_xor(q, 16); q += __shfl_xor(q, 32);
-                if (fq == 0) __hip_atomic_fetch_add(ss + row, (unsigned long long)(q * 1048576.0f + 0.5f), __ATOMIC_RELAXED, __HIP_MEMORY_SCOPE_AGENT);
+                    for (int n = 0; n < 2; ++n) *(f32x4*)(out + off + bj * HALF + n * 16) = bs[bj][n] + acc[ai][bj][m][n];
                 asm volatile("" ::: "memory"); }
     }
 };
+
 __device__ __forceinline__ f32x2 gelu_pk(f32x2 v) {
     const f32x2 av = __builtin_elementwise_abs(v), d = av * 0.2316418882f + 1.0f;
     f32x2 t; t.x = __builtin_amdgcn_rcpf(d.x); t.y = __builtin_amdgcn_rcpf(d.y);
@@ -88,17 +82,8 @@
 template <int N> __device__ __forceinline__ float row_ror(float x) { return __builtin_bit_cast(float, __builtin_amdgcn_update_dpp(0, __builtin_bit_cast(int, x), 0x120 + N, 0xf, 0xf, false)); }
 struct EpiGlu {
     static constexpr bool PERM = true, AFTER_DRAIN = false;
-    bf16_t* ACT; const float* cw; const float* cb; float* edge; PG8_LAS float* xb; int dff; const unsigned long long* ss; float inv_nk, eps;
-    __device__ __forceinline__ void operator()(const f32x4 (&acc_)[2][2][4][2], const Unit& u, int wr, int wc, int fr, int fq) const {
-        f32x4 acc[2][2][4][2];
-#pragma unroll
-        for (int ai = 0; ai < 2; ++ai)
-#pragma unroll
-            for (int m = 0; m < 4; ++m) { const float rs = __builtin_amdgcn_rsqf(ss_val(ss[u.pm * BM + ai * HALF + wr * 64 + m * 16 + fr]) * inv_nk + eps);
-#pragma unroll
-                for (int bj = 0; bj < 2; ++bj)
-#pragma unroll
-                    for (int n = 0; n < 2; ++n) acc[ai][bj][m][n] = acc_[ai][bj][m][n] * rs; }
+    bf16_t* ACT; const float* cw; const float* cb; float* edge; PG8_LAS float* xb; int dff;
+    __device__ __forceinline__ void operator()(const f32x4 (&acc)[2][2][4][2], const Unit& u, int wr, int wc, int fr, int fq) const {
         const int f0 = u.pn * 128 + wc * 32 + 8 * fq;
         if (fr >= 14) {
 #pragma unroll
@@ -287,7 +272,6 @@
 constexpr size_t WS_WDN = 434 * MiB;
 constexpr size_t WS_WPL = 522 * MiB;
 constexpr size_t WS_H = 530 * MiB;
-
 constexpr size_t WS_BA = 594 * MiB;
 constexpr size_t WS_BETA = 596 * MiB;
 constexpr size_t WS_G = 597 * MiB;
@@ -298,9 +282,7 @@
 constexpr size_t WS_YB = 1622 * MiB;
 constexpr size_t WS_MIXED = 1686 * MiB;
 constexpr size_t WS_EDGE = 1750 * MiB;
-constexpr size_t WS_SS = 1760 * MiB;
-constexpr size_t SS_BYTES = (size_t)9 * 16384 * 8;
-constexpr size_t WS_END = 1762 * MiB;
+constexpr size_t WS_END = 1760 * MiB;
 static_assert(WS_WIN + (size_t)4 * NIN * D * 2 <= WS_WOUT && WS_WUP + (size_t)4 * 2 * DFF * D * 2 <= WS_WDN && WS_WDN + (size_t)4 * D * DFF * 2 <= WS_WPL, "ws map");
 static_assert(WS_PROJ + (size_t)M * NPROJ * 2 <= WS_BIG2 && WS_BIG2 + (size_t)3 * M * D * 4 <= WS_O, "ws map");
 
@@ -334,9 +316,9 @@
 DI float fsilu(float x) { return x * frcp(1.0f + fexp(-x)); }
 DI float gelu_erf(float x) { return 0.5f * x * (1.0f + erff(x * 0.70710678118654752f)); }
 
-DI void transpose_item(const float* W, int ldw, int src_col0, int k0, bf16* WT, int K, int dst_row0, LAS float* scr, int lane, const float* ksc = nullptr) {
+DI void transpose_item(const float* W, int ldw, int src_col0, int k0, bf16* WT, int K, int dst_row0, LAS float* scr, int lane) {
 #pragma unroll 8
-    for (int i = 0; i < 32; ++i) { const int kk = 2 * i + (lane >> 5); scr[kk * 33 + (lane & 31)] = W[(size_t)(k0 + kk) * ldw + src_col0 + (lane & 31)] * (ksc ? ksc[k0 + kk] : 1.0f); }
+    for (int i = 0; i < 32; ++i) { const int kk = 2 * i + (lane >> 5); scr[kk * 33 + (lane & 31)] = W[(size_t)(k0 + kk) * ldw + src_col0 + (lane & 31)]; }
     asm volatile("s_waitcnt lgkmcnt(0)" ::: "memory");
     const int c = lane & 7;
 #pragma unroll
@@ -355,14 +337,14 @@
         const int l = it / IT_LAYER; int r = it % IT_LAYER;
         if (r < IT_IN) { const int nblk = NIN / 32, kb = r / nblk, nb = r % nblk; const int n0 = 32 * nb;
             const int sc = n0 < 8192 ? n0 : (n0 < NPROJ ? n0 + 32 : 8192 + (n0 - NPROJ));
-            transpose_item(inp(T, I_WIN) + (size_t)l * D * NIN, NIN, sc, 64 * kb, (bf16*)(ws + WS_WIN) + (size_t)l * NIN * D, D, n0, scr, lane, inp(T, I_NMW) + l * D); continue; }
+            transpose_item(inp(T, I_WIN) + (size_t)l * D * NIN, NIN, sc, 64 * kb, (bf16*)(ws + WS_WIN) + (size_t)l * NIN * D, D, n0, scr, lane); continue; }
         r -= IT_IN;
         if (r < IT_OUT) { const int nblk = D / 32, kb = r / nblk, nb = r % nblk;
             transpose_item(inp(T, I_WOUT) + (size_t)l * D * D, D, 32 * nb, 64 * kb, (bf16*)(ws + WS_WOUT) + (size_t)l * D * D, D, 32 * nb, scr, lane); continue; }
         r -= IT_OUT;
         if (r < IT_UP) { const int nblk = 2 * DFF / 32, kb = r / nblk, nb = r % nblk;
             const int n0 = 32 * nb, sc = ((n0 >> 7) & 1) * DFF + 128 * (n0 >> 8) + (n0 & 127);
-            transpose_item(inp(T, I_WUP) + (size_t)l * D * 2 * DFF, 2 * DFF, sc, 64 * kb, (bf16*)(ws + WS_WUP) + (size_t)l * 2 * DFF * D, D, n0, scr, lane, inp(T, I_NFW) + l * D); continue; }
+            transpose_item(inp(T, I_WUP) + (size_t)l * D * 2 * DFF, 2 * DFF, sc, 64 * kb, (bf16*)(ws + WS_WUP) + (size_t)l * 2 * DFF * D, D, n0, scr, lane); continue; }
         r -= IT_UP;
         if (r < IT_DN) { const int nblk = D / 32, kb = r / nblk, nb = r % nblk;
             transpose_item(inp(T, I_WDN) + (size_t)l * DFF * D, D, 32 * nb, 64 * kb, (bf16*)(ws + WS_WDN) + (size_t)l * D * DFF, DFF, 32 * nb, scr, lane); continue; }
@@ -370,14 +352,6 @@
         { const int g = r / 128, rr = r % 128, kb = rr / 16, nb = rr % 16;
             transpose_item(inp(T, I_PW) + (size_t)(l * 4 + g) * 512 * 512, 512, 32 * nb, 64 * kb, (bf16*)(ws + WS_WPL) + (size_t)l * D * 512, 512, g * 512 + 32 * nb, scr, lane); }
     }
-    { const float* x = inp(T, I_X); bf16* xb = (bf16*)(ws + WS_H); unsigned long long* ss = (unsigned long long*)(ws + WS_SS);
-      for (int m = gw; m < M; m += ngw) { const f32x4* xr = (const f32x4*)(x + (size_t)m * D) + lane; f32x4 v[8]; float s = 0.f;
-#pragma unroll
-          for (int j = 0; j < 8; ++j) { v[j] = xr[64 * j]; s += (v[j].x * v[j].x + v[j].y * v[j].y) + (v[j].z * v[j].z + v[j].w * v[j].w); }
-          s = wave_sum(s); v2u* o = (v2u*)(xb + (size_t)m * D) + lane;
-#pragma unroll
-          for (int j = 0; j < 8; ++j) { v2u p; p.x = pk2(v[j].x, v[j].y); p.y = pk2(v[j].z, v[j].w); o[64 * j] = p; }
-          if (lane == 0) ss[m] = (unsigned long long)(s * 1048576.0f + 0.5f); } }
 }
 
 DI void ph_rmsnorm_bf16(const float* x, const float* w, bf16* out) {
@@ -392,13 +366,20 @@
         for (int j = 0; j < 8; ++j) { const f32x4 ww = ((const f32x4*)w)[lane + 64 * j]; v2u p; p.x = pk2(v[j].x * rstd * ww.x, v[j].y * rstd * ww.y); p.y = pk2(v[j].z * rstd * ww.z, v[j].w * rstd * ww.w); o[64 * j] = p; }
     }
 }
-DI void ph_final_norm(float* x, const float* w, const unsigned long long* ss) {
-    const int tid = otid();
-    for (size_t e = (size_t)blockIdx.x * NTHREADS + tid; e < (size_t)M * D / 4; e += (size_t)gridDim.x * NTHREADS) {
-        const int m = (int)(e >> 9), c4 = (int)(e & 511); const float rs = frsq(pg8::ss_val(ss[m]) * (1.0f / D) + EPS);
-        const f32x4 v = ((const f32x4*)x)[e], ww = ((const f32x4*)w)[c4]; ((f32x4*)x)[e] = (f32x4){v.x * rs * ww.x, v.y * rs * ww.y, v.z * rs * ww.z, v.w * rs * ww.w}; }
-}
-DI void ph_ba(PTab T, int l, const unsigned long long* ss) {
+DI void ph_rmsnorm_f32(const float* x, const float* w, float* out) {
+    const int tid = otid(), lane = tid & 63, wave = __builtin_amdgcn_readfirstlane(tid >> 6), gw = blockIdx.x * NWAVES + wave, ngw = gridDim.x * NWAVES;
+    for (int m = gw; m < M; m += ngw) {
+        const f32x4* xr = (const f32x4*)(x + (size_t)m * D) + lane; f32x4 v[8]; float s = 0.f;
+#pragma unroll
+        for (int j = 0; j < 8; ++j) { v[j] = xr[64 * j]; s += (v[j].x * v[j].x + v[j].y * v[j].y) + (v[j].z * v[j].z + v[j].w * v[j].w); }
+        const float rstd = 1.0f / sqrtf(wave_sum(s) * (1.0f / D) + EPS);
+        f32x4* o = (f32x4*)(out + (size_t)m * D) + lane;
+#pragma unroll
+        for (int j = 0; j < 8; ++j) { const f32x4 ww = ((const f32x4*)w)[lane + 64 * j]; o[64 * j] = (f32x4){v[j].x * rstd * ww.x, v[j].y * rstd * ww.y, v[j].z * rstd * ww.z, v[j].w * rstd * ww.w}; }
+    }
+}
+
+DI void ph_ba(PTab T, int l) {
     const int tid = otid(), lane = tid & 63, wave = __builtin_amdgcn_readfirstlane(tid >> 6), gw = blockIdx.x * NWAVES + wave, ngw = gridDim.x * NWAVES; (void)lane; (void)gw; (void)ngw;
     unsigned char* const ws = wsp(T); (void)ws;
     const bf16* H = (const bf16*)(ws + WS_H); const bf16* Wt = (const bf16*)(ws + WS_WIN) + ((size_t)l * NIN + NPROJ) * D; float* BA = (float*)(ws + WS_BA);
@@ -410,7 +391,7 @@
         for (int k0 = 0; k0 < D; k0 += 32) { const bf16x8 a = *(const bf16x8*)(ap + k0), b0 = *(const bf16x8*)(b0p + k0), b1 = *(const bf16x8*)(b1p + k0);
             acc0 = __builtin_amdgcn_mfma_f32_16x16x32_bf16(a, b0, acc0, 0, 0, 0); acc1 = __builtin_amdgcn_mfma_f32_16x16x32_bf16(a, b1, acc1, 0, 0, 0); }
 #pragma unroll
-        for (int j = 0; j < 4; ++j) { const int row = wt * 16 + 4 * g + j; const float rs = frsq(pg8::ss_val(ss[row]) * (1.0f / D) + EPS); float* o = BA + (size_t)row * 32; o[r] = acc0[j] * rs; o[16 + r] = acc1[j] * rs; }
+        for (int j = 0; j < 4; ++j) { float* o = BA + (size_t)(wt * 16 + 4 * g + j) * 32; o[r] = acc0[j]; o[16 + r] = acc1[j]; }
     }
 }
 
@@ -496,24 +477,22 @@
     }
 }
 DI void ph_mix(PTab T, int l) {
-    const int tid = otid(), lane = tid & 63, wave = __builtin_amdgcn_readfirstlane(tid >> 6), gw = blockIdx.x * NWAVES + wave, ngw = gridDim.x * NWAVES;
-    unsigned char* const ws = wsp(T);
-    const bf16* P = (const bf16*)(ws + WS_PROJ); const float* O = (const float*)(ws + WS_O); const bf16* YB = (const bf16*)(ws + WS_YB); bf16* MX = (bf16*)(ws + WS_MIXED);
-    const float gn0 = inp(T, I_GNW)[l * HD + 2 * lane], gn1 = inp(T, I_GNW)[l * HD + 2 * lane + 1]; const float* ps = inp(T, I_PS) + l * D;
-    for (int m = gw; m < M; m += ngw) {
-#pragma unroll
-        for (int half = 0; half < 2; ++half) {
-            f32x2_t o[8]; unsigned z[8], ga[8], gb[8], yb[8]; f32x2_t sc[8];
-#pragma unroll
-            for (int i = 0; i < 8; ++i) { const int col = (half * 8 + i) * HD + 2 * lane; o[i] = *(const f32x2_t*)(O + (size_t)m * D + col); z[i] = *(const unsigned*)(P + (size_t)m * NPROJ + C_Z + col);
-                ga[i] = *(const unsigned*)(P + (size_t)m * NPROJ + C_GA + col); gb[i] = *(const unsigned*)(P + (size_t)m * NPROJ + C_GB + col); yb[i] = *(const unsigned*)(YB + (size_t)m * D + col); sc[i] = *(const f32x2_t*)(ps + col); }
-#pragma unroll
-            for (int i = 0; i < 8; ++i) { const int col = (half * 8 + i) * HD + 2 * lane;
-                const float rstd = frsq(wave_sum(o[i].x * o[i].x + o[i].y * o[i].y) * (1.0f / HD) + EPS);
-                const float ya0 = o[i].x * rstd * gn0 * fsilu(lo16(z[i])), ya1 = o[i].y * rstd * gn1 * fsilu(hi16(z[i]));
-                const float r0 = fsigmoid(lo16(ga[i])) * ya0 + fsigmoid(lo16(gb[i])) * lo16(yb[i]) * sc[i].x, r1 = fsigmoid(hi16(ga[i])) * ya1 + fsigmoid(hi16(gb[i])) * hi16(yb[i]) * sc[i].y;
-                *(unsigned*)(MX + (size_t)m * D + col) = pk2(r0, r1); }
-        }
+    const int tid = otid(); unsigned char* const ws = wsp(T);
+    const bf16* P = (const bf16*)(ws + WS_PROJ); const bf16* Y = (const bf16*)(ws + WS_O); const float* SSO = (const float*)(ws + WS_G); const bf16* YB = (const bf16*)(ws + WS_YB); bf16* MX = (bf16*)(ws + WS_MIXED);
+    const float* gnw = inp(T, I_GNW) + l * HD; const float* ps = inp(T, I_PS) + l * D;
+    for (int e = blockIdx.x * NTHREADS + tid; e < M * (D / 8); e += gridDim.x * NTHREADS) {
+        const int m = e >> 8, cb = e & 255, col = 8 * cb, hh = cb >> 4;
+        const v4u o = *(const v4u*)(Y + (size_t)m * D + col), z = *(const v4u*)(P + (size_t)m * NPROJ + C_Z + col), ga = *(const v4u*)(P + (size_t)m * NPROJ + C_GA + col),
+                  gb = *(const v4u*)(P + (size_t)m * NPROJ + C_GB + col), yb = *(const v4u*)(YB + (size_t)m * D + col);
+        const float rstd = frsq(SSO[(size_t)m * 16 + hh] * (1.0f / HD) + EPS);
+        const f32x4 g0 = *(const f32x4*)(gnw + (col & 127)), g1 = *(const f32x4*)(gnw + (col & 127) + 4), s0 = *(const f32x4*)(ps + col), s1 = *(const f32x4*)(ps + col + 4);
+        v4u r;
+#pragma unroll
+        for (int i = 0; i < 4; ++i) { const float gl = (i < 2) ? g0[2 * i] : g1[2 * i - 4], gh = (i < 2) ? g0[2 * i + 1] : g1[2 * i - 3], sl = (i < 2) ? s0[2 * i] : s1[2 * i - 4], sh = (i < 2) ? s0[2 * i + 1] : s1[2 * i - 3];
+            const float a = fsigmoid(lo16(ga[i])) * (lo16(o[i]) * rstd * gl * fsilu(lo16(z[i]))) + fsigmoid(lo16(gb[i])) * lo16(yb[i]) * sl;
+            const float c = fsigmoid(hi16(ga[i])) * (hi16(o[i]) * rstd * gh * fsilu(hi16(z[i]))) + fsigmoid(hi16(gb[i])) * hi16(yb[i]) * sh;
+            r[i] = pk2(a, c); }
+        *(v4u*)(MX + (size_t)m * D + col) = r;
     }
 }
 DI void ph_glu_fix(PTab T, int l) {
@@ -542,28 +521,37 @@
     return mk8(a.x * fa.x, a.y * fa.y, a.z * fa.z, a.w * fa.w, b.x * fb.x, b.y * fb.y, b.z * fb.z, b.w * fb.w); }
 DI bf16x8 frag_col(const LAS float* p, int stride) { return mk8(p[0], p[stride], p[2 * stride], p[3 * stride], p[4 * stride], p[5 * stride], p[6 * stride], p[7 * stride]); }
 
-constexpr int OFF_WT = 0, OFF_QDT = 16384, OFF_ATT = 32768, OFF_KE = 38912, OFF_U = 55296, SHARED_BYTES = 55296, UNIT_BYTES = 88064;
+constexpr int OFF_WT = 0, OFF_QDT = 16384, OFF_KE = 32768, OFF_ATT = 49152, OFF_U = 55296, MAIN_BYTES = 49152, ATT_BYTES = 6144, UNIT_BYTES = 71680;
 constexpr int NUNITS = BATCH * NH * (SEQ / 64);
 static_assert((size_t)NUNITS * UNIT_BYTES <= 384 * MiB, "gdn image fits its region");
 constexpr int QS = 132, LS = 68;
 constexpr int L_QN = 0, L_KN = 64 * QS * 4, L_VN = 2 * 64 * QS * 4, L_LM = 3 * 64 * QS * 4, L_TM = L_LM + 64 * LS * 4, L_VEC = L_TM + 64 * LS * 4;
-static_assert(L_VEC + 5 * 256 <= 143360, "chunk-local LDS map");
-
-DI void gdn_chunk_unit(PTab T, int l, LAS unsigned char* lds, int unit) {
+static_assert(L_VEC + 5 * 256 <= 161792, "chunk-local LDS map");
+
+#define LDS_BAR() do { asm volatile("s_waitcnt lgkmcnt(0)" ::: "memory"); __builtin_amdgcn_s_barrier(); asm volatile("" ::: "memory"); } while (0)
+struct ChunkIn { unsigned raw[3][11]; float b_raw, a_raw; };
+DI void gdn_chunk_load(PTab T, int unit, ChunkIn& in, int lane, int w) {
+    unsigned char* const ws = wsp(T);
+    const int bh = unit >> 6, n = unit & 63, b = bh >> 4, hh = bh & 15, m0 = b * SEQ + n * 64;
+    const bf16* P = (const bf16*)(ws + WS_PROJ) + (size_t)hh * HD + 2 * lane;
+#pragma unroll
+    for (int sec = 0; sec < 3; ++sec)
+#pragma unroll
+        for (int i = 0; i < 11; ++i) { const int rr = 8 * w - 3 + i; in.raw[sec][i] = (n * 64 + rr >= 0) ? *(const unsigned*)(P + (size_t)(m0 + rr) * NPROJ + sec * D) : 0u; }
+    if (w == 0) { const float* ba = (const float*)(ws + WS_BA) + (size_t)(m0 + lane) * 32; in.b_raw = ba[hh]; in.a_raw = ba[16 + hh]; } else { in.b_raw = 0.f; in.a_raw = 0.f; }
+}
+DI void gdn_chunk_unit(PTab T, int l, LAS unsigned char* lds, int unit, int next_unit, ChunkIn& in) {
     const int tid = otid(), lane = tid & 63, w = __builtin_amdgcn_readfirstlane(tid >> 6), c = lane & 31, h = lane >> 5;
     unsigned char* const ws = wsp(T);
-    const int bh = unit >> 6, n = unit & 63, b = bh >> 4, hh = bh & 15, m0 = b * SEQ + n * 64;
+    const int bh = unit >> 6, hh = bh & 15;
     LAS float* QN = (LAS float*)(lds + L_QN); LAS float* KN = (LAS float*)(lds + L_KN); LAS float* VN = (LAS float*)(lds + L_VN);
     LAS float* LM = (LAS float*)(lds + L_LM); LAS float* TM = (LAS float*)(lds + L_TM);
     LAS float* VG = (LAS float*)(lds + L_VEC); LAS float* VBETA = VG + 64; LAS float* VEG = VG + 128; LAS float* VEKE = VG + 192; LAS float* VBEG = VG + 256;
     unsigned char* const ub = ws + WS_BIG2 + (size_t)unit * UNIT_BYTES;
     {
-        const bf16* P = (const bf16*)(ws + WS_PROJ) + (size_t)hh * HD + 2 * lane; const float* cw = inp(T, I_CQW) + (size_t)l * 4 * 3 * D + hh * HD + 2 * lane;
+        const float* cw = inp(T, I_CQW) + (size_t)l * 4 * 3 * D + hh * HD + 2 * lane;
 #pragma unroll
         for (int sec = 0; sec < 3; ++sec) {
-            unsigned raw[11];
-#pragma unroll
-            for (int i = 0; i < 11; ++i) { const int rr = 8 * w - 3 + i; raw[i] = (n * 64 + rr >= 0) ? *(const unsigned*)(P + (size_t)(m0 + rr) * NPROJ + sec * D) : 0u; }
             float w0[4], w1[4];
 #pragma unroll
             for (int j = 0; j < 4; ++j) { w0[j] = cw[(size_t)j * 3 * D + sec * D]; w1[j] = cw[(size_t)j * 3 * D + sec * D + 1]; }
@@ -572,15 +560,14 @@
             for (int r = 0; r < 8; ++r) {
                 float a0 = 0.f, a1 = 0.f;
 #pragma unroll
-                for (int j = 0; j < 4; ++j) { a0 += w0[j] * lo16(raw[r + j]); a1 += w1[j] * hi16(raw[r + j]); }
+                for (int j = 0; j < 4; ++j) { a0 += w0[j] * lo16(in.raw[sec][r + j]); a1 += w1[j] * hi16(in.raw[sec][r + j]); }
                 a0 = fsilu(a0); a1 = fsilu(a1);
                 if (sec < 2) { const float ss = wave_sum(a0 * a0 + a1 * a1); float sc = frsq(ss + EPS); if (sec == 0) sc *= 0.08838834764831845f; a0 *= sc; a1 *= sc; }
                 *(LAS f32x2_t*)(dst + (8 * w + r) * QS) = (f32x2_t){a0, a1};
             }
         }
         if (w == 0) {
-            const float* ba = (const float*)(ws + WS_BA) + (size_t)(m0 + lane) * 32;
-            const float beta = sigmoidf_(ba[hh]); const float g = -expf(inp(T, I_ALOG)[l * NH + hh]) * softplusf_(ba[16 + hh] + inp(T, I_DTB)[l * NH + hh]);
+            const float beta = sigmoidf_(in.b_raw); const float g = -expf(inp(T, I_ALOG)[l * NH + hh]) * softplusf_(in.a_raw + inp(T, I_DTB)[l * NH + hh]);
             float G = g;
 #pragma unroll
             for (int o = 1; o < 64; o <<= 1) { const float t = __shfl_up(G, o); if (lane >= o) G += t; }
@@ -588,8 +575,9 @@
             VG[lane] = G; VBETA[lane] = beta; VEG[lane] = eg; VEKE[lane] = expf(G63 - G); VBEG[lane] = beta * eg;
             if (lane == 63) ((float*)(ws + WS_BETA))[unit] = eg;
         }
-    }
-    __syncthreads();
+        if (next_unit >= 0) gdn_chunk_load(T, next_unit, in, lane, w);
+    }
+    LDS_BAR();
     if (w < 3) {
         const int ti = (w == 0) ? 0 : 1, tj = (w == 2) ? 1 : 0;
         f32x16 acc = zero16();
@@ -601,7 +589,7 @@
 #pragma unroll
             for (int q = 0; q < 4; ++q) { const int ip = ip0 + q; LM[ip * LS + jp] = (ip > jp) ? Bi[q] * acc[4 * g4 + q] * fexp(Gi[q] - Gj) : 0.f; } }
     }
-    __syncthreads();
+    LDS_BAR();
     if (w == 0) {
         const int blk = h; const LAS float* Lp = LM + (32 * blk) * LS + 32 * blk; float t[32];
 #pragma unroll
@@ -654,7 +642,7 @@
             for (int d = 0; d < 4; ++d) { const LAS float* p = KN + tok0 * QS + 32 * d + c;
                 *(bf16x8*)(ub + OFF_KE + ((d * 2 + tj) * 2 + s) * 1024 + lane * 16) = mk8(p[0] * fa.x, p[QS] * fa.y, p[2 * QS] * fa.z, p[3 * QS] * fa.w, p[8 * QS] * fb.x, p[9 * QS] * fb.y, p[10 * QS] * fb.z, p[11 * QS] * fb.w); } }
     }
-    __syncthreads();
+    LDS_BAR();
     {
         const int d = w >> 1, ti = w & 1; f32x16 acc = zero16();
 #pragma unroll
@@ -670,65 +658,81 @@
 #pragma unroll
         for (int ks = 0; ks < 4; ++ks) if (ks < 2 || ti == 1)
             acc = MFMA32(frag_row_s(TM + (32 * ti + c) * LS + 16 * ks + 8 * h, VBETA + 16 * ks + 8 * h), frag_col(VN + (16 * ks + 8 * h) * QS + 32 * vt + c, QS), acc);
-        f32x4* up = (f32x4*)(ub + OFF_U + (ti * 4 + vt) * 4096 + lane * 64);
-#pragma unroll
-        for (int g4 = 0; g4 < 4; ++g4) up[g4] = (f32x4){acc[4 * g4], acc[4 * g4 + 1], acc[4 * g4 + 2], acc[4 * g4 + 3]};
-    }
-    __syncthreads();
+        *(bf16x8*)(ub + OFF_U + ((ti * 4 + vt) * 2 + 0) * 1024 + lane * 16) = PACK_STEP(acc, 0);
+        *(bf16x8*)(ub + OFF_U + ((ti * 4 + vt) * 2 + 1) * 1024 + lane * 16) = PACK_STEP(acc, 1);
+    }
+    LDS_BAR();
 }
 DI void ph_gdn_chunks(PTab T, int l, LAS unsigned char* lds) {
-    for (int unit = blockIdx.x; unit < NUNITS; unit += gridDim.x) gdn_chunk_unit(T, l, lds, unit);
-}
-
+    const int per = NUNITS / gridDim.x, u0 = blockIdx.x * per, u1 = (blockIdx.x == gridDim.x - 1) ? NUNITS : u0 + per;
+    const int tid = otid(), lane = tid & 63, w = __builtin_amdgcn_readfirstlane(tid >> 6);
+    ChunkIn in; if (u0 < u1) gdn_chunk_load(T, u0, in, lane, w);
+    for (int unit = u0; unit < u1; ++unit) gdn_chunk_unit(T, l, lds, unit, unit + 1 < u1 ? unit + 1 : -1, in);
+}
+
+constexpr int SC_ATT = 3 * MAIN_BYTES, SC_SSX = SC_ATT + 2 * ATT_BYTES, SC_END = SC_SSX + 2048;
 #define SCAN_BAR() do { asm volatile("" ::: "memory"); __builtin_amdgcn_s_barrier(); asm volatile("" ::: "memory"); } while (0)
+DI f32x16 unpack16(const bf16x8 a, const bf16x8 b) {
+    const v4u ua = __builtin_bit_cast(v4u, a), ub = __builtin_bit_cast(v4u, b); f32x16 r;
+#pragma unroll
+    for (int i = 0; i < 4; ++i) { r[2 * i] = lo16(ua[i]); r[2 * i + 1] = hi16(ua[i]); r[8 + 2 * i] = lo16(ub[i]); r[8 + 2 * i + 1] = hi16(ub[i]); }
+    return r;
+}
 DI void ph_gdn_scan(PTab T, LAS unsigned char* lds, int bh) {
     const int tid = otid(), lane = tid & 63, w = __builtin_amdgcn_readfirstlane(tid >> 6), c = lane & 31, h = lane >> 5;
     unsigned char* const ws = wsp(T);
     const unsigned char* const gb = ws + WS_BIG2 + (size_t)bh * 64 * UNIT_BYTES;
+    const int b = bh >> 4, hh = bh & 15;
     if (w >= 4) {
-        for (int f = w - 4; f < 54; f += 4) __builtin_amdgcn_global_load_lds((const unsigned*)(gb + f * 1024 + lane * 16), (LAS unsigned*)(lds + f * 1024), 16, 0, 0);
-        asm volatile("s_waitcnt vmcnt(0)" ::: "memory"); SCAN_BAR();
+        const int lw = w - 4;
+        float* const sso = (float*)(ws + WS_G) + (size_t)(b * SEQ) * 16 + hh;
+#define DMA_MAIN(nn) do { const unsigned char* src_ = gb + (size_t)(nn) * UNIT_BYTES; LAS unsigned char* dst_ = lds + ((nn) % 3) * MAIN_BYTES; \
+        _Pragma("unroll") for (int f_ = 0; f_ < 12; ++f_) __builtin_amdgcn_global_load_lds((const unsigned*)(src_ + (lw + 4 * f_) * 1024 + lane * 16), (LAS unsigned*)(dst_ + (lw + 4 * f_) * 1024), 16, 0, 0); } while (0)
+#define DMA_ATT(nn) do { const unsigned char* src_ = gb + (size_t)(nn) * UNIT_BYTES + OFF_ATT; LAS unsigned char* dst_ = lds + SC_ATT + ((nn) & 1) * ATT_BYTES; \
+        for (int f_ = lw; f_ < 6; f_ += 4) __builtin_amdgcn_global_load_lds((const unsigned*)(src_ + f_ * 1024 + lane * 16), (LAS unsigned*)(dst_ + f_ * 1024), 16, 0, 0); } while (0)
+        DMA_ATT(0); DMA_MAIN(0); DMA_MAIN(1);
+        asm volatile("s_waitcnt vmcnt(12)" ::: "memory"); SCAN_BAR();
         for (int n = 0; n < 64; ++n) {
-            if (n + 1 < 64) { const unsigned char* src = gb + (size_t)(n + 1) * UNIT_BYTES; LAS unsigned char* dst = lds + ((n + 1) & 1) * SHARED_BYTES;
-                for (int f = w - 4; f < 54; f += 4) __builtin_amdgcn_global_load_lds((const unsigned*)(src + f * 1024 + lane * 16), (LAS unsigned*)(dst + f * 1024), 16, 0, 0); }
-            asm volatile("s_waitcnt vmcnt(0)" ::: "memory"); SCAN_BAR();
-        }
+            if (n + 1 < 64) DMA_ATT(n + 1);
+            if (n + 2 < 64) { DMA_MAIN(n + 2); }
+            if (n > 0 && lw == 0) {
+                const LAS float* sx = (const LAS float*)(lds + SC_SSX + ((n - 1) & 1) * 1024);
+                sso[(size_t)((n - 1) * 64 + lane) * 16] = (sx[lane] + sx[64 + lane]) + (sx[128 + lane] + sx[192 + lane]);
+            }
+            if (n + 2 < 64) asm volatile("s_waitcnt vmcnt(12) lgkmcnt(0)" ::: "memory"); else asm volatile("s_waitcnt vmcnt(0) lgkmcnt(0)" ::: "memory");
+            SCAN_BAR();
+        }
+        if (lw == 0) { const LAS float* sx = (const LAS float*)(lds + SC_SSX + (63 & 1) * 1024); sso[(size_t)(63 * 64 + lane) * 16] = (sx[lane] + sx[64 + lane]) + (sx[128 + lane] + sx[192 + lane]); }
+#undef DMA_MAIN
+#undef DMA_ATT
         return;
     }
     const float decv = ((const float*)(ws + WS_BETA))[bh * 64 + lane];
-    const int b = bh >> 4, hh = bh & 15;
-    float* const Ob = (float*)(ws + WS_O) + (size_t)b * SEQ * D + hh * HD + 32 * w;
-    const int loff = 4 * h * D + c;
-    const unsigned char* const ubase = gb + OFF_U + w * 4096 + lane * 64;
+    bf16* const Yb = (bf16*)(ws + WS_O) + (size_t)(b * SEQ + c) * D + hh * HD + 32 * w + 4 * h;
+    const unsigned char* const ubase = gb + OFF_U + (w * 2) * 1024 + lane * 16;
     f32x16 S[4], P0, P1;
 #pragma unroll
     for (int d = 0; d < 4; ++d) S[d] = zero16();
-    { const f32x4* up = (const f32x4*)ubase; const f32x4* up1 = (const f32x4*)(ubase + 4 * 4096);
-#pragma unroll
-      for (int g4 = 0; g4 < 4; ++g4) { const f32x4 a = up[g4], bq = up1[g4];
-#pragma unroll
-          for (int q = 0; q < 4; ++q) { P0[4 * g4 + q] = a[q]; P1[4 * g4 + q] = bq[q]; } } }
+    { const bf16x8 a0 = *(const bf16x8*)(ubase), a1 = *(const bf16x8*)(ubase + 1024), b0 = *(const bf16x8*)(ubase + 8192), b1 = *(const bf16x8*)(ubase + 8192 + 1024);
+      P0 = unpack16(a0, a1); P1 = unpack16(b0, b1); }
     asm volatile("s_waitcnt vmcnt(0)" ::: "memory"); SCAN_BAR();
     for (int n = 0; n < 64; ++n) {
-        const LAS unsigned char* buf = lds + (n & 1) * SHARED_BYTES;
+        const LAS unsigned char* buf = lds + (n % 3) * MAIN_BYTES; const LAS unsigned char* abuf = lds + SC_ATT + (n & 1) * ATT_BYTES;
         const float dec0 = __shfl(decv, n);
+        const int nn = (n + 1 < 64) ? n + 1 : n;
+        const bf16x8 ua0 = *(const bf16x8*)(ubase + (size_t)nn * UNIT_BYTES), ua1 = *(const bf16x8*)(ubase + (size_t)nn * UNIT_BYTES + 1024),
+                     ub0 = *(const bf16x8*)(ubase + (size_t)nn * UNIT_BYTES + 8192), ub1 = *(const bf16x8*)(ubase + (size_t)nn * UNIT_BYTES + 8192 + 1024);
         f32x16 O0 = zero16(), O1 = zero16();
 #define FR(off, idx) (*(const LAS bf16x8*)(buf + (off) + (idx) * 1024 + lane * 16))
+#define FA(idx) (*(const LAS bf16x8*)(abuf + (idx) * 1024 + lane * 16))
 #pragma unroll
         for (int d = 0; d < 4; ++d)
 #pragma unroll
             for (int s = 0; s < 2; ++s) { const bf16x8 sb = PACK_STEP(S[d], s);
                 P0 = MFMA32(FR(OFF_WT, (d * 2 + 0) * 2 + s), sb, P0); P1 = MFMA32(FR(OFF_WT, (d * 2 + 1) * 2 + s), sb, P1);
-                O0 = MFMA32(FR(OFF_QDT, (d * 2 + 0) * 2 + s), sb, O0); O1 = MFMA32(FR(OFF_QDT, (d * 2 + 1) * 2 + s), sb, O1); asm volatile("" ::: "memory"); }
+                O0 = MFMA32(sb, FR(OFF_QDT, (d * 2 + 0) * 2 + s), O0); O1 = MFMA32(sb, FR(OFF_QDT, (d * 2 + 1) * 2 + s), O1); asm volatile("" ::: "memory"); }
         float dec = dec0; asm volatile("" : "+v"(dec) : "v"(P0[15]), "v"(P1[15]));
         const bf16x8 v00 = PACK_STEP(P0, 0), v01 = PACK_STEP(P0, 1), v10 = PACK_STEP(P1, 0), v11 = PACK_STEP(P1, 1);
-        f32x16 U0, U1;
-        { const int nn = (n + 1 < 64) ? n + 1 : n;
-          const f32x4* up = (const f32x4*)(ubase + (size_t)nn * UNIT_BYTES); const f32x4* up1 = (const f32x4*)(ubase + (size_t)nn * UNIT_BYTES + 4 * 4096);
-#pragma unroll
-          for (int g4 = 0; g4 < 4; ++g4) { const f32x4 a = up[g4], bq = up1[g4];
-#pragma unroll
-              for (int q = 0; q < 4; ++q) { U0[4 * g4 + q] = a[q]; U1[4 * g4 + q] = bq[q]; } } }
 #pragma unroll
         for (int d = 0; d < 4; ++d) {
 #pragma unroll
@@ -737,16 +741,21 @@
             S[d] = MFMA32(FR(OFF_KE, (d * 2 + 1) * 2 + 0), v10, S[d]); S[d] = MFMA32(FR(OFF_KE, (d * 2 + 1) * 2 + 1), v11, S[d]);
             asm volatile("" ::: "memory");
         }
-        O0 = MFMA32(FR(OFF_ATT, 0), v00, O0); O0 = MFMA32(FR(OFF_ATT, 1), v01, O0);
-        O1 = MFMA32(FR(OFF_ATT, 2), v00, O1); O1 = MFMA32(FR(OFF_ATT, 3), v01, O1);
-        O1 = MFMA32(FR(OFF_ATT, 4), v10, O1); O1 = MFMA32(FR(OFF_ATT, 5), v11, O1);
+        O0 = MFMA32(v00, FA(0), O0); O0 = MFMA32(v01, FA(1), O0);
+        O1 = MFMA32(v00, FA(2), O1); O1 = MFMA32(v01, FA(3), O1);
+        O1 = MFMA32(v10, FA(4), O1); O1 = MFMA32(v11, FA(5), O1);
 #undef FR
-        float* const ob = Ob + (size_t)(n * 64) * D;
-#pragma unroll
-        for (int g4 = 0; g4 < 4; ++g4)
-#pragma unroll
-            for (int q = 0; q < 4; ++q) { float* r0 = ob + (size_t)(8 * g4 + q) * D; r0[loff] = O0[4 * g4 + q]; r0[32 * D + loff] = O1[4 * g4 + q]; }
-        P0 = U0; P1 = U1;
+#undef FA
+        { float q0 = 0.f, q1 = 0.f;
+#pragma unroll
+          for (int i = 0; i < 16; ++i) { q0 += O0[i] * O0[i]; q1 += O1[i] * O1[i]; }
+          q0 += __shfl_xor(q0, 32); q1 += __shfl_xor(q1, 32);
+          ((LAS float*)(lds + SC_SSX + (n & 1) * 1024))[w * 64 + lane] = h ? q1 : q0; }
+        { bf16* y0 = Yb + (size_t)(n * 64) * D;
+#pragma unroll
+          for (int g4 = 0; g4 < 4; ++g4) { v2u a, bq; a.x = cvtpk(O0[4 * g4], O0[4 * g4 + 1]); a.y = cvtpk(O0[4 * g4 + 2], O0[4 * g4 + 3]); bq.x = cvtpk(O1[4 * g4], O1[4 * g4 + 1]); bq.y = cvtpk(O1[4 * g4 + 2], O1[4 * g4 + 3]);
+              *(v2u*)(y0 + 8 * g4) = a; *(v2u*)(y0 + (size_t)32 * D + 8 * g4) = bq; } }
+        P0 = unpack16(ua0, ua1); P1 = unpack16(ub0, ub1);
         asm volatile("s_waitcnt lgkmcnt(0)" ::: "memory"); SCAN_BAR();
     }
 }
@@ -818,8 +827,8 @@
     __syncthreads();
 }
 constexpr int RING_BYTES = 131072;
-constexpr int MISC_OFF = 143360;
-constexpr int LDS_BYTES = 147456;
+constexpr int MISC_OFF = 161792;
+constexpr int LDS_BYTES = 162816;
 constexpr int CW_BAR = 4096;
 constexpr size_t CTL_ZERO_BYTES = 1 * MiB;
 
@@ -837,13 +846,16 @@
 #endif
 #define GRID_BAR() xcd_barrier(bar)
 #define WSB(off) ((bf16*)(wsp(T) + (off)))
-#define SSP(k) ((unsigned long long*)(wsp(T) + WS_SS) + (size_t)(k) * M)
 #define OPQ(x) opq_s((int)(x))
 DI int opq_s(int x) { asm volatile("" : "+s"(x)); return x; }
 template <int l> DI void layer_body(PTab T, LAS unsigned char* lds, const XcdBarrier& bar) {
-        ph_ba(T, l, SSP(2 * l));
+        for (int rep_ = 0; rep_ < REP_EW; ++rep_) {
+            ph_rmsnorm_bf16(l == 0 ? inp(T, I_X) : outp(T), inp(T, I_NMW) + l * D, WSB(WS_H));
+        }
+        GRID_BAR();
+        ph_ba(T, l);
         { pg8::Gemm g{WSB(WS_H), WSB(WS_WIN) + (size_t)l * NIN * D, M, NPROJ, D, D, D, 0};
-          pg8::StaticOrder S; S.init(M, NPROJ, OPQ(gridDim.x), OPQ(blockIdx.x)); pg8::EpiBf16 E{WSB(WS_PROJ), NPROJ, SSP(2 * l), 1.0f / D, EPS};
+          pg8::StaticOrder S; S.init(M, NPROJ, OPQ(gridDim.x), OPQ(blockIdx.x)); pg8::EpiBf16 E{WSB(WS_PROJ), NPROJ};
           pg8::gemm_phase<pg8::EpiBf16, pg8::StaticOrder, true, true>(lds, g, S, E); }
         GRID_BAR();
         for (int rep_ = 0; rep_ < REP_CHUNK; ++rep_) {
@@ -855,7 +867,7 @@
         GRID_BAR();
         if (blockIdx.x < BATCH * NH) { for (int rep_ = 0; rep_ < REP_SCAN; ++rep_) { if (rep_) __syncthreads(); ph_gdn_scan(T, lds, blockIdx.x); } }
         else { pg8::Gemm g{WSB(WS_POOLED), WSB(WS_WPL) + (size_t)l * D * 512, M, D, 512, D, 512, 2};
-          pg8::StaticOrder S; S.init(M, D, OPQ(gridDim.x) - BATCH * NH, OPQ(blockIdx.x) - BATCH * NH); pg8::EpiBf16 E{WSB(WS_YB), D, nullptr, 0.f, 0.f};
+          pg8::StaticOrder S; S.init(M, D, OPQ(gridDim.x) - BATCH * NH, OPQ(blockIdx.x) - BATCH * NH); pg8::EpiBf16 E{WSB(WS_YB), D};
           pg8::gemm_phase<pg8::EpiBf16, pg8::StaticOrder, true, true>(lds, g, S, E); }
         GRID_BAR();
         for (int rep_ = 0; rep_ < REP_EW; ++rep_) {
@@ -863,21 +875,26 @@
         }
         GRID_BAR();
         { pg8::Gemm g{WSB(WS_MIXED), WSB(WS_WOUT) + (size_t)l * D * D, M, D, D, D, D, 0};
-          pg8::StaticOrder S; S.init(M, D, OPQ(gridDim.x), OPQ(blockIdx.x)); pg8::EpiResF32 E{l == 0 ? inp(T, I_X) : outp(T), outp(T), WSB(WS_H), SSP(2 * l + 1), D};
+          pg8::StaticOrder S; S.init(M, D, OPQ(gridDim.x), OPQ(blockIdx.x)); pg8::EpiResF32 E{l == 0 ? inp(T, I_X) : outp(T), outp(T), D};
           pg8::gemm_phase<pg8::EpiResF32, pg8::StaticOrder, true, true>(lds, g, S, E); }
+        GRID_BAR();
+        for (int rep_ = 0; rep_ < REP_EW; ++rep_) {
+            ph_rmsnorm_bf16(outp(T), inp(T, I_NFW) + l * D, WSB(WS_H));
+        }
         GRID_BAR();
         { pg8::Gemm g{WSB(WS_H), WSB(WS_WUP) + (size_t)l * 2 * DFF * D, M, 2 * DFF, D, D, D, 0};
           pg8::StaticOrder S; S.init(M, 2 * DFF, OPQ(gridDim.x), OPQ(blockIdx.x));
-          pg8::EpiGlu E{WSB(WS_BIG2), inp(T, I_CFW) + (size_t)l * 3 * DFF, inp(T, I_CFB) + (size_t)l * DFF, (float*)(wsp(T) + WS_EDGE), (LAS float*)(lds + RING_BYTES), DFF, SSP(2 * l + 1), 1.0f / D, EPS};
+          pg8::EpiGlu E{WSB(WS_BIG2), inp(T, I_CFW) + (size_t)l * 3 * DFF, inp(T, I_CFB) + (size_t)l * DFF, (float*)(wsp(T) + WS_EDGE), (LAS float*)(lds + RING_BYTES), DFF};
           pg8::gemm_phase<pg8::EpiGlu, pg8::StaticOrder, true, true>(lds, g, S, E); }
         GRID_BAR();
         ph_glu_fix(T, l);
         GRID_BAR();
         { pg8::Gemm g{WSB(WS_BIG2), WSB(WS_WDN) + (size_t)l * D * DFF, M, D, DFF, DFF, DFF, 0};
-          pg8::StaticOrder S; S.init(M, D, OPQ(gridDim.x), OPQ(blockIdx.x)); pg8::EpiResF32 E{outp(T), outp(T), WSB(WS_H), SSP(2 * l + 2), D};
+          pg8::StaticOrder S; S.init(M, D, OPQ(gridDim.x), OPQ(blockIdx.x)); pg8::EpiResF32 E{outp(T), outp(T), D};
           pg8::gemm_phase<pg8::EpiResF32, pg8::StaticOrder, true, true>(lds, g, S, E); }
         GRID_BAR();
 }
+static_assert(SC_END <= MISC_OFF && L_VEC + 5 * 256 <= MISC_OFF && RING_BYTES + 4096 <= MISC_OFF, "LDS map");
 constexpr int TAB_OFF = MISC_OFF + 256;
 __global__ void __launch_bounds__(NTHREADS, 2) mega_fwd(Ctx c) {
     extern __shared__ __attribute__((aligned(16))) unsigned char lds_raw[];
@@ -895,7 +912,7 @@
     GRID_BAR();
     layer_body<0>(T, lds, bar); layer_body<1>(T, lds, bar); layer_body<2>(T, lds, bar); layer_body<3>(T, lds, bar);
     const bool poison = __hip_atomic_load((unsigned*)(wsp(T) + WS_CTL) + CW_BAR + XB_TMO, __ATOMIC_RELAXED, __HIP_MEMORY_SCOPE_AGENT) != 0u;
-    ph_final_norm(outp(T), inp(T, I_NFIN), SSP(8));
+    ph_rmsnorm_f32(outp(T), inp(T, I_NFIN), outp(T));
     if (poison) { asm volatile("s_waitcnt vmcnt(0)" ::: "memory"); float* X = outp(T); const float q = __builtin_nanf(""); for (size_t e = (size_t)blockIdx.x * NTHREADS + threadIdx.x; e < (size_t)M * D; e += (size_t)gridDim.x * NTHREADS) X[e] = q; }
 #undef GRID_BAR
 #undef WSB
@@ -914,7 +931,6 @@
     }
     if (grid < 0) return;
     if (hipMemsetAsync((char*)d_ws + WS_CTL, 0, CTL_ZERO_BYTES, stream) != hipSuccess) return;
-    if (hipMemsetAsync((char*)d_ws + WS_SS, 0, SS_BYTES, stream) != hipSuccess) return;
     Ctx c{};
     for (int i = 0; i < 16; ++i) c.in[i] = (const float*)d_in[i];
     c.out = (float*)d_out; c.ws = (unsigned char*)d_ws;
```
